# Kernel optimization log

Measured on AMD Instinct MI355X. Metric: run time of the kernel, lower is better.

## Reference

```python
"""Hybrid YOCO-style decoder trunk: DEPTH pre-norm residual layers.

Layers 0..N_A-1: differential attention (Diff-Transformer) with a shared T5
relative-position bias, followed by a SwiGLU FFN.
After the last A layer (including its FFN) one shared K/V is computed from the
residual stream; layers N_A..DEPTH-1 use stick-breaking attention (no softmax,
no positional encoding, strictly causal) against that single K/V, each with its
own query/output projections, followed by a SwiGLU FFN. Final RMSNorm.

Input  x: (BATCH, SEQ, D_MODEL) float32
Output  : (BATCH, SEQ, D_MODEL)
"""
import math
import jax, jax.numpy as jnp
from jax import lax

D_MODEL = 2048
BATCH = 2
SEQ = 8192
DEPTH = 4

N_A = DEPTH // 2
N_B = DEPTH - N_A
DIFF_HEADS = 16
DIFF_HEAD_DIM = D_MODEL // DIFF_HEADS // 2
DIFF_V_DIM = 2 * DIFF_HEAD_DIM
SB_HEADS = 16
SB_HEAD_DIM = D_MODEL // SB_HEADS
D_FF = -(-8 * D_MODEL // (3 * 256)) * 256
N_BUCKETS = 32
MAX_DISTANCE = 128
Q_BLOCK = 128
RMS_EPS = 1e-5


def rmsnorm(x, g):
    xf = x.astype(jnp.float32)
    y = xf * lax.rsqrt(jnp.mean(xf * xf, axis=-1, keepdims=True) + RMS_EPS)
    return (y * g.astype(jnp.float32)).astype(x.dtype)


def t5_bucket(rel):
    """Causal T5 bucket of distance rel = q_pos - k_pos (>= 0 where used)."""
    max_exact = N_BUCKETS // 2
    n = jnp.maximum(rel, 0)
    nf = jnp.maximum(n, 1).astype(jnp.float32)
    large = max_exact + (jnp.log(nf / max_exact) / math.log(MAX_DISTANCE / max_exact)
                         * (N_BUCKETS - max_exact)).astype(jnp.int32)
    large = jnp.minimum(large, N_BUCKETS - 1)
    return jnp.where(n < max_exact, n, large)


def lambda_init_fn(layer):
    return 0.8 - 0.6 * math.exp(-0.3 * layer)


def diff_attention(h, w_qkv, w_o, lq1, lk1, lq2, lk2, subln_g, rel_bias, lambda_init):
    B, S, _ = h.shape
    H, dh, dv = DIFF_HEADS, DIFF_HEAD_DIM, DIFF_V_DIM
    nb = S // Q_BLOCK
    qkv = h @ w_qkv
    q, k, v = jnp.split(qkv, 3, axis=-1)
    q = q.reshape(B, S, 2 * H, dh).transpose(0, 2, 1, 3) * (dh ** -0.5)
    k = k.reshape(B, S, 2 * H, dh).transpose(0, 2, 1, 3)
    v = v.reshape(B, S, H, dv).transpose(0, 2, 1, 3)
    lam = (jnp.exp(jnp.sum(lq1.astype(jnp.float32) * lk1.astype(jnp.float32)))
           - jnp.exp(jnp.sum(lq2.astype(jnp.float32) * lk2.astype(jnp.float32)))
           + lambda_init)
    k_pos = jnp.arange(S)
    qb = q.reshape(B, 2 * H, nb, Q_BLOCK, dh).transpose(2, 0, 1, 3, 4)

    def block(args):
        qi, i = args
        q_pos = i * Q_BLOCK + jnp.arange(Q_BLOCK)
        rel = q_pos[:, None] - k_pos[None, :]
        bias = jnp.transpose(rel_bias[t5_bucket(rel)], (2, 0, 1)).astype(jnp.float32)
        s = jnp.einsum('bhqd,bhkd->bhqk', qi, k).astype(jnp.float32)
        s = s.reshape(B, H, 2, Q_BLOCK, S) + bias[None, :, None]
        s = jnp.where(rel >= 0, s, -jnp.inf)
        p = jax.nn.softmax(s, axis=-1)
        a = p[:, :, 0] - lam * p[:, :, 1]
        return jnp.einsum('bhqk,bhkd->bhqd', a.astype(v.dtype), v)

    o = lax.map(block, (qb, jnp.arange(nb)))
    o = o.transpose(1, 2, 0, 3, 4).reshape(B, H, S, dv)
    o = rmsnorm(o, subln_g) * (1.0 - lambda_init)
    o = o.transpose(0, 2, 1, 3).reshape(B, S, H * dv)
    return o @ w_o


def shared_kv(h, kv_norm_g, w_kv):
    B, S, _ = h.shape
    kv = rmsnorm(h, kv_norm_g) @ w_kv
    k, v = jnp.split(kv, 2, axis=-1)
    k = k.reshape(B, S, SB_HEADS, SB_HEAD_DIM).transpose(0, 2, 1, 3)
    v = v.reshape(B, S, SB_HEADS, SB_HEAD_DIM).transpose(0, 2, 1, 3)
    return k, v


def stick_breaking(h, w_q, w_o, k, v):
    B, S, _ = h.shape
    H, dh = SB_HEADS, SB_HEAD_DIM
    nb = S // Q_BLOCK
    q = (h @ w_q).reshape(B, S, H, dh).transpose(0, 2, 1, 3) * (dh ** -0.5)
    qb = q.reshape(B, H, nb, Q_BLOCK, dh).transpose(2, 0, 1, 3, 4)
    k_pos = jnp.arange(S)

    def block(args):
        qi, i = args
        q_pos = i * Q_BLOCK + jnp.arange(Q_BLOCK)
        causal = k_pos[None, :] < q_pos[:, None]
        z = jnp.einsum('bhqd,bhkd->bhqk', qi, k).astype(jnp.float32)
        log_not = jnp.where(causal, jax.nn.log_sigmoid(-z), 0.0)
        after = lax.cumsum(log_not, axis=log_not.ndim - 1, reverse=True) - log_not
        a = jnp.where(causal, jnp.exp(jax.nn.log_sigmoid(z) + after), 0.0)
        return jnp.einsum('bhqk,bhkd->bhqd', a.astype(v.dtype), v)

    o = lax.map(block, (qb, jnp.arange(nb)))
    o = o.transpose(1, 0, 3, 2, 4).reshape(B, S, H * dh)
    return o @ w_o


def swiglu(h, w_gate, w_up, w_down):
    return (jax.nn.silu(h @ w_gate) * (h @ w_up)) @ w_down


def setup_inputs(seed: int = 0) -> dict:
    key = jax.random.key(seed)
    ks = jax.random.split(key, 20)
    D, F = D_MODEL, D_FF
    f32 = jnp.float32

    def w(k, shape, fan_in):
        return jax.random.normal(k, shape, f32) * (fan_in ** -0.5)

    def gain(k, shape):
        return 1.0 + 0.02 * jax.random.normal(k, shape, f32)

    return {
        "x": jax.random.normal(ks[0], (BATCH, SEQ, D), f32),
        "rel_bias": 0.5 * jax.random.normal(ks[1], (N_BUCKETS, DIFF_HEADS), f32),
        "attn_norm_g": gain(ks[2], (DEPTH, D)),
        "ffn_norm_g": gain(ks[3], (DEPTH, D)),
        "diff_w_qkv": w(ks[4], (N_A, D, 3 * D), D),
        "diff_w_o": w(ks[5], (N_A, D, D), D),
        "diff_lambda_q1": 0.1 * jax.random.normal(ks[6], (N_A, DIFF_HEAD_DIM), f32),
        "diff_lambda_k1": 0.1 * jax.random.normal(ks[7], (N_A, DIFF_HEAD_DIM), f32),
        "diff_lambda_q2": 0.1 * jax.random.normal(ks[8], (N_A, DIFF_HEAD_DIM), f32),
        "diff_lambda_k2": 0.1 * jax.random.normal(ks[9], (N_A, DIFF_HEAD_DIM), f32),
        "diff_subln_g": gain(ks[10], (N_A, DIFF_V_DIM)),
        "kv_norm_g": gain(ks[11], (D,)),
        "sb_w_kv": w(ks[12], (D, 2 * D), D),
        "sb_w_q": w(ks[13], (N_B, D, D), D),
        "sb_w_o": w(ks[14], (N_B, D, D), D),
        "ffn_w_gate": w(ks[15], (DEPTH, D, F), D),
        "ffn_w_up": w(ks[16], (DEPTH, D, F), D),
        "ffn_w_down": w(ks[17], (DEPTH, F, D), F),
        "final_norm_g": gain(ks[18], (D,)),
    }


def reference(x, rel_bias, attn_norm_g, ffn_norm_g, diff_w_qkv, diff_w_o,
              diff_lambda_q1, diff_lambda_k1, diff_lambda_q2, diff_lambda_k2,
              diff_subln_g, kv_norm_g, sb_w_kv, sb_w_q, sb_w_o,
              ffn_w_gate, ffn_w_up, ffn_w_down, final_norm_g):
    h = x
    k_sh = v_sh = None
    for l in range(DEPTH):
        if l == N_A:
            k_sh, v_sh = shared_kv(h, kv_norm_g, sb_w_kv)
        hn = rmsnorm(h, attn_norm_g[l])
        if l < N_A:
            mix = diff_attention(hn, diff_w_qkv[l], diff_w_o[l],
                                 diff_lambda_q1[l], diff_lambda_k1[l],
                                 diff_lambda_q2[l], diff_lambda_k2[l],
                                 diff_subln_g[l], rel_bias, lambda_init_fn(l))
        else:
            j = l - N_A
            mix = stick_breaking(hn, sb_w_q[j], sb_w_o[j], k_sh, v_sh)
        h = h + mix
        h = h + swiglu(rmsnorm(h, ffn_norm_g[l]), ffn_w_gate[l], ffn_w_up[l], ffn_w_down[l])
    return rmsnorm(h, final_norm_g)
```

## Files before the change

kernel.hip:

```cpp
#include <hip/hip_runtime.h>
#include <hip/hip_cooperative_groups.h>
#include <cstdio>
#include <cstdint>
#include <cmath>
namespace cg = cooperative_groups;
namespace pg8 {
#define PG8_LAS __attribute__((address_space(3)))
typedef unsigned short bf16_t;
typedef short bf16x8 __attribute__((ext_vector_type(8)));
typedef float f32x4 __attribute__((ext_vector_type(4)));
typedef unsigned u32x4 __attribute__((ext_vector_type(4)));
constexpr int BM = 256, BK = 64, HALF = 128, HTB = HALF * BK * 2  , STAGE_BYTES = 8 * HTB, NXCD = 8, WGM = 8;

__host__ __device__ __forceinline__ int lds_byte(int r, int c) { const int st = (r >> 4) * 2 + (c >> 5), rr = r & 15, cc = c & 31, ob = rr * 64 + cc * 2; return st * 1024 + (ob ^ (((ob >> 9) & 1) << 5)); }
__host__ __device__ __forceinline__ void stage_rc(int b, int& R, int& C) { const int st = b / 1024, sb = b % 1024, swz = sb ^ (((sb >> 9) & 1) << 5); R = (st >> 1) * 16 + swz / 64; C = (st & 1) * 32 + (swz % 64) / 2; }
__host__ __device__ __forceinline__ int perm32(int rho) { const int n = rho >> 4, i = rho & 15; return 8 * (i >> 2) + 4 * n + (i & 3); }

struct Unit { int pm, pn; };
struct Gemm { const bf16_t* A; const bf16_t* Bt; int M, N, K; };

struct StaticOrder {
    int nM, nN, nwg, G, c;
    __host__ __device__ void init(int M, int N, int G_, int c_) { nM = M / BM; nN = N / BM; nwg = nM * nN; G = G_; c = c_; }
    __host__ __device__ bool next(int i, Unit& u) const {
        const long L = (long)i * G + c; if (L >= nwg) return false;
        int wgid = (int)L; { const int q = nwg / NXCD, r = nwg % NXCD, xcd = wgid % NXCD, off = wgid / NXCD; wgid = (xcd < r ? xcd * (q + 1) : r * (q + 1) + (xcd - r) * q) + off; }
        const int nig = WGM * nN, gid = wgid / nig, fm = gid * WGM, gsz = (nM - fm) < WGM ? (nM - fm) : WGM;
        u.pm = fm + ((wgid % nig) % gsz); u.pn = (wgid % nig) / gsz; return true;
    }
    __device__ __forceinline__ void a_ready(const Unit&) const {}
    __device__ __forceinline__ void done(const Unit&) const {}
};

__device__ __forceinline__ unsigned cvt_pk_bf16(float lo, float hi) { unsigned r; asm volatile("v_cvt_pk_bf16_f32 %0, %1, %2" : "=v"(r) : "v"(lo), "v"(hi)); return r; }
typedef float f32x2 __attribute__((ext_vector_type(2)));

typedef unsigned u32x2e __attribute__((ext_vector_type(2)));
struct EpiBf16 {
    static constexpr bool PERM = true, AFTER_DRAIN = false;
    bf16_t* O; int ldc; int split_cols; size_t split_stride; float scale0;
    __device__ __forceinline__ void operator()(const f32x4 (&acc)[2][2][4][2], const Unit& u, int wr, int wc, int fr, int fq) const {
        const int row0 = u.pm * BM + wr * 64 + fr; int colt = u.pn * BM; bf16_t* base = O;
        float sc = 1.f; if (split_cols) { const int t = colt / split_cols; base += (size_t)t * split_stride; colt -= t * split_cols; if (t == 0) sc = scale0; }
        const int col0 = colt + wc * 32 + 8 * fq;
#pragma unroll
        for (int ai = 0; ai < 2; ++ai)
#pragma unroll
            for (int m = 0; m < 4; ++m) { bf16_t* rowp = base + (size_t)(row0 + ai * HALF + m * 16) * ldc + col0;
#pragma unroll
                for (int bj = 0; bj < 2; ++bj) { f32x4 v0 = acc[ai][bj][m][0] * sc, v1 = acc[ai][bj][m][1] * sc;
                    u32x4 w; w.x = cvt_pk_bf16(v0[0], v0[1]); w.y = cvt_pk_bf16(v0[2], v0[3]); w.z = cvt_pk_bf16(v1[0], v1[1]); w.w = cvt_pk_bf16(v1[2], v1[3]);
                    *(u32x4*)(rowp + bj * HALF) = w; } }
    }
};
struct EpiRes {
    static constexpr bool PERM = false, AFTER_DRAIN = false;
    const float* base; float* out; int ldc;
    __device__ __forceinline__ void operator()(const f32x4 (&acc)[2][2][4][2], const Unit& u, int wr, int wc, int fr, int fq) const {
        const int col0 = u.pn * BM + wc * 32 + 4 * fq;
#pragma unroll
        for (int ai = 0; ai < 2; ++ai)
#pragma unroll
            for (int m = 0; m < 4; ++m) { const size_t off = (size_t)(u.pm * BM + ai * HALF + wr * 64 + m * 16 + fr) * ldc + col0;
#pragma unroll
                for (int bj = 0; bj < 2; ++bj)
#pragma unroll
                    for (int n = 0; n < 2; ++n) { const f32x4 bs = *(const f32x4*)(base + off + bj * HALF + n * 16); *(f32x4*)(out + off + bj * HALF + n * 16) = bs + acc[ai][bj][m][n]; } }
    }
};
struct EpiSwiGLU {
    static constexpr bool PERM = true, AFTER_DRAIN = false;
    bf16_t* O; int ldc;
    __device__ __forceinline__ static float silu_mul(float g, float u) { return g * u * __builtin_amdgcn_rcpf(1.0f + __builtin_amdgcn_exp2f(-1.4426950408889634f * g)); }
    __device__ __forceinline__ void operator()(const f32x4 (&acc)[2][2][4][2], const Unit& u, int wr, int wc, int fr, int fq) const {
        const int row0 = u.pm * BM + wr * 64 + fr; const int col0 = u.pn * HALF + wc * 32 + 8 * fq;
#pragma unroll
        for (int ai = 0; ai < 2; ++ai)
#pragma unroll
            for (int m = 0; m < 4; ++m) { bf16_t* rowp = O + (size_t)(row0 + ai * HALF + m * 16) * ldc + col0;
                const f32x4 g0 = acc[ai][0][m][0], g1 = acc[ai][0][m][1], u0 = acc[ai][1][m][0], u1 = acc[ai][1][m][1];
                u32x4 w; w.x = cvt_pk_bf16(silu_mul(g0[0], u0[0]), silu_mul(g0[1], u0[1])); w.y = cvt_pk_bf16(silu_mul(g0[2], u0[2]), silu_mul(g0[3], u0[3]));
                w.z = cvt_pk_bf16(silu_mul(g1[0], u1[0]), silu_mul(g1[1], u1[1])); w.w = cvt_pk_bf16(silu_mul(g1[2], u1[2]), silu_mul(g1[3], u1[3]));
                *(u32x4*)rowp = w; }
    }
};

struct EpiVT {
    static constexpr bool PERM = true, AFTER_DRAIN = false;
    bf16_t* O;
    __device__ __forceinline__ void operator()(const f32x4 (&acc)[2][2][4][2], const Unit& u, int wr, int wc, int fr, int fq) const {
        const int row0 = u.pm * BM + wr * 64 + fr; const int col0 = u.pn * BM + wc * 32 + 8 * fq;
#pragma unroll
        for (int ai = 0; ai < 2; ++ai)
#pragma unroll
            for (int m = 0; m < 4; ++m) { const int ch = row0 + ai * HALF + m * 16;
#pragma unroll
                for (int bj = 0; bj < 2; ++bj) { const int col = col0 + bj * HALF; const f32x4 v0 = acc[ai][bj][m][0], v1 = acc[ai][bj][m][1];
                    u32x4 w; w.x = cvt_pk_bf16(v0[0], v0[1]); w.y = cvt_pk_bf16(v0[2], v0[3]); w.z = cvt_pk_bf16(v1[0], v1[1]); w.w = cvt_pk_bf16(v1[2], v1[3]);
                    *(u32x4*)(O + ((size_t)(col >> 6) * 2048 + ch) * 64 + (col & 63)) = w; } }
    }
};

template <class Epi, class Sched, bool ALIGN_EPI = false, bool SP2 = false>
__device__ __forceinline__ void gemm_phase(PG8_LAS unsigned char* lds, const Gemm g, const Sched& S, const Epi& E) {
    int tid_ = threadIdx.x; asm volatile("" : "+v"(tid_));
    const int tid = tid_, wid = __builtin_amdgcn_readfirstlane(tid >> 6), lane = tid & 63, wr = wid >> 2, wc = wid & 3, fr = lane & 15, fq = lane >> 4;
    const int K = g.K, nt = K / BK;
    unsigned voffA[2], voffB[2];
#pragma unroll
    for (int i = 0; i < 2; ++i) { int R, C; stage_rc(tid * 16 + i * 8192, R, C); const int Rb = Epi::PERM ? ((R & ~31) + perm32(R & 31)) : R;
        voffA[i] = (unsigned)(R * K + C) * 2u; voffB[i] = (unsigned)(Rb * K + C) * 2u; }
    const size_t kstep = (size_t)(BK * 2);
    const size_t hstep = (size_t)HALF * K * 2;
    const size_t tstep = 2 * hstep;
    const unsigned ldsw = (unsigned)wid * 1024u;
    const int aoff = lds_byte(wr * 64 + fr, fq * 8), boff = lds_byte(wc * 32 + fr, fq * 8);
#define PG8_SA(b, h) (((b) * 2 + (h)) * HTB)
#define PG8_SB(b, h) ((4 + (b) * 2 + (h)) * HTB)
#define PG8_STAGE(bufoff, gbase, voff) do { _Pragma("unroll") for (int _i = 0; _i < 2; ++_i) \
        __builtin_amdgcn_global_load_lds((const unsigned*)((const char*)(gbase) + (voff)[_i]), (PG8_LAS unsigned*)(lds + (bufoff) + ldsw + _i * 8192), 16, 0, 0); } while (0)
#define PG8_LDA(dst, b, h) do { _Pragma("unroll") for (int m = 0; m < 4; ++m) _Pragma("unroll") for (int k = 0; k < 2; ++k) dst[m][k] = *(const PG8_LAS bf16x8*)(lds + PG8_SA(b, h) + aoff + m * 2048 + k * 1024); } while (0)
#define PG8_LDB(dst, b, h) do { _Pragma("unroll") for (int n = 0; n < 2; ++n) _Pragma("unroll") for (int k = 0; k < 2; ++k) dst[n][k] = *(const PG8_LAS bf16x8*)(lds + PG8_SB(b, h) + boff + n * 2048 + k * 1024); } while (0)
#define PG8_MMA(ai, bj, At, Bt) do { __builtin_amdgcn_s_setprio(1); _Pragma("unroll") for (int m = 0; m < 4; ++m) _Pragma("unroll") for (int n = 0; n < 2; ++n) _Pragma("unroll") for (int k = 0; k < 2; ++k) \
        acc[ai][bj][m][n] = __builtin_amdgcn_mfma_f32_16x16x32_bf16(Bt[n][k], At[m][k], acc[ai][bj][m][n], 0, 0, 0); __builtin_amdgcn_s_setprio(0); } while (0)
#define PG8_WAIT_V(n) asm volatile("s_waitcnt vmcnt(" #n ")" ::: "memory")
#define PG8_WAIT_L(n) asm volatile("s_waitcnt lgkmcnt(" #n ")" ::: "memory")
#define PG8_BAR __builtin_amdgcn_s_barrier()
#define PG8_SCHED __builtin_amdgcn_sched_barrier(0)
    Unit cur, nxt; int ui = 0;
    if (!S.next(0, cur)) return;
    f32x4 acc[2][2][4][2];
#pragma unroll
    for (int a = 0; a < 2; ++a)
#pragma unroll
        for (int b = 0; b < 2; ++b)
#pragma unroll
            for (int m = 0; m < 4; ++m)
#pragma unroll
                for (int n = 0; n < 2; ++n) acc[a][b][m][n] = (f32x4){0.f, 0.f, 0.f, 0.f};
    bf16x8 At[4][2], B0[2][2], B1[2][2];
    const char* cA = (const char*)g.A + (size_t)cur.pm * tstep; const char* cB = (const char*)g.Bt + (size_t)cur.pn * tstep;
    S.a_ready(cur);
    if constexpr (SP2) {
        PG8_STAGE(PG8_SB(0, 0), cB, voffB); PG8_STAGE(PG8_SB(0, 1), cB + hstep, voffB); PG8_STAGE(PG8_SA(0, 0), cA, voffA); PG8_STAGE(PG8_SA(0, 1), cA + hstep, voffA);
        if (wr == 1) PG8_BAR;
        PG8_WAIT_V(2); PG8_BAR;
        PG8_STAGE(PG8_SB(1, 0), cB + kstep, voffB); PG8_STAGE(PG8_SA(1, 0), cA + kstep, voffA); PG8_STAGE(PG8_SB(1, 1), cB + hstep + kstep, voffB);
        PG8_WAIT_V(6); PG8_BAR;
    } else {
        PG8_STAGE(PG8_SB(0, 0), cB, voffB); PG8_STAGE(PG8_SA(0, 0), cA, voffA); PG8_STAGE(PG8_SB(0, 1), cB + hstep, voffB); PG8_STAGE(PG8_SA(0, 1), cA + hstep, voffA);
        if (wr == 1) PG8_BAR;
        PG8_WAIT_V(4); PG8_BAR;
        PG8_STAGE(PG8_SB(1, 0), cB + kstep, voffB); PG8_STAGE(PG8_SA(1, 0), cA + kstep, voffA); PG8_STAGE(PG8_SB(1, 1), cB + hstep + kstep, voffB);
        PG8_WAIT_V(6); PG8_BAR;
    }
    for (;;) {
        const bool has_next = S.next(ui + 1, nxt);
        const char* nA = has_next ? (const char*)g.A + (size_t)nxt.pm * tstep : cA; const char* nB = has_next ? (const char*)g.Bt + (size_t)nxt.pn * tstep : cB;
        for (int t = 0; t < nt; t += 2) {
            const bool last = (t == nt - 2);
            const char* a1 = cA + (size_t)(t + 1) * kstep;
            const char* a2 = last ? nA : cA + (size_t)(t + 2) * kstep; const char* b2 = last ? nB : cB + (size_t)(t + 2) * kstep;
            const char* a3 = a2 + kstep; const char* b3 = b2 + kstep;
            if (last && has_next) S.a_ready(nxt);
            if constexpr (SP2) {
            PG8_LDB(B0, 0, 0); PG8_LDB(B1, 0, 1); PG8_SCHED; PG8_LDA(At, 0, 0); PG8_STAGE(PG8_SA(1, 1), a1 + hstep, voffA);
            PG8_WAIT_V(8); PG8_WAIT_L(0); PG8_BAR; PG8_MMA(0, 0, At, B0); PG8_MMA(0, 1, At, B1); PG8_BAR; PG8_SCHED;
            PG8_LDA(At, 0, 1); PG8_STAGE(PG8_SB(0, 0), b2, voffB); PG8_STAGE(PG8_SB(0, 1), b2 + hstep, voffB); PG8_STAGE(PG8_SA(0, 0), a2, voffA);
            PG8_WAIT_V(8); PG8_WAIT_L(0); PG8_BAR; PG8_MMA(1, 0, At, B0); PG8_MMA(1, 1, At, B1); PG8_BAR; PG8_SCHED;
            PG8_LDB(B0, 1, 0); PG8_LDB(B1, 1, 1); PG8_SCHED; PG8_LDA(At, 1, 0); PG8_STAGE(PG8_SA(0, 1), a2 + hstep, voffA);
            PG8_WAIT_V(8); PG8_WAIT_L(0); PG8_BAR; PG8_MMA(0, 0, At, B0); PG8_MMA(0, 1, At, B1); PG8_BAR; PG8_SCHED;
            PG8_LDA(At, 1, 1); PG8_STAGE(PG8_SB(1, 0), b3, voffB); PG8_STAGE(PG8_SB(1, 1), b3 + hstep, voffB); PG8_STAGE(PG8_SA(1, 0), a3, voffA);
            PG8_WAIT_V(8); PG8_WAIT_L(0); PG8_BAR; PG8_MMA(1, 0, At, B0); PG8_MMA(1, 1, At, B1); PG8_BAR; PG8_SCHED;
            } else {
            PG8_LDB(B0, 0, 0); PG8_SCHED; PG8_LDA(At, 0, 0); PG8_STAGE(PG8_SA(1, 1), a1 + hstep, voffA);
            PG8_WAIT_L(8); PG8_BAR; PG8_WAIT_L(0); PG8_MMA(0, 0, At, B0); PG8_BAR; PG8_SCHED;
            PG8_LDB(B1, 0, 1); PG8_STAGE(PG8_SB(0, 0), b2, voffB);
            PG8_BAR; PG8_WAIT_L(0); PG8_MMA(0, 1, At, B1); PG8_BAR;
            PG8_LDA(At, 0, 1); PG8_STAGE(PG8_SA(0, 0), a2, voffA);
            PG8_BAR; PG8_WAIT_L(0); PG8_MMA(1, 0, At, B0); PG8_BAR; PG8_SCHED;
            PG8_STAGE(PG8_SB(0, 1), b2 + hstep, voffB);
            PG8_WAIT_V(6); PG8_BAR; PG8_MMA(1, 1, At, B1); PG8_BAR;
            PG8_LDB(B0, 1, 0); PG8_SCHED; PG8_LDA(At, 1, 0); PG8_STAGE(PG8_SA(0, 1), a2 + hstep, voffA);
            PG8_WAIT_L(8); PG8_BAR; PG8_WAIT_L(0); PG8_MMA(0, 0, At, B0); PG8_BAR; PG8_SCHED;
            PG8_LDB(B1, 1, 1); PG8_STAGE(PG8_SB(1, 0), b3, voffB);
            PG8_BAR; PG8_WAIT_L(0); PG8_MMA(0, 1, At, B1); PG8_BAR;
            PG8_LDA(At, 1, 1); PG8_STAGE(PG8_SA(1, 0), a3, voffA);
            PG8_BAR; PG8_WAIT_L(0); PG8_MMA(1, 0, At, B0); PG8_BAR; PG8_SCHED;
            PG8_STAGE(PG8_SB(1, 1), b3 + hstep, voffB);
            PG8_WAIT_V(6); PG8_BAR; PG8_MMA(1, 1, At, B1); PG8_BAR;
            }
        }
        if constexpr (ALIGN_EPI) { if (wr == 0) PG8_BAR; }
        if constexpr (!Epi::AFTER_DRAIN) { E(acc, cur, wr, wc, fr, fq); S.done(cur); }
        if (!has_next) break;
#pragma unroll
        for (int a = 0; a < 2; ++a)
#pragma unroll
            for (int b = 0; b < 2; ++b)
#pragma unroll
                for (int m = 0; m < 4; ++m)
#pragma unroll
                    for (int n = 0; n < 2; ++n) acc[a][b][m][n] = (f32x4){0.f, 0.f, 0.f, 0.f};
        cur = nxt; cA = nA; cB = nB; ++ui;
        if constexpr (ALIGN_EPI) { if (wr == 1) PG8_BAR; }
    }
    PG8_WAIT_V(0);
    if constexpr (!ALIGN_EPI) { if (wr == 0) PG8_BAR; }
    PG8_BAR;
    if constexpr (Epi::AFTER_DRAIN) { E.fused(acc, cur, wr, wc, fr, fq, lds, wid, lane); S.done(cur); }
#undef PG8_SA
#undef PG8_SB
#undef PG8_STAGE
#undef PG8_LDA
#undef PG8_LDB
#undef PG8_MMA
#undef PG8_WAIT_V
#undef PG8_WAIT_L
#undef PG8_BAR
#undef PG8_SCHED
}
}

#define LAS __attribute__((address_space(3)))
typedef unsigned short bf16;
typedef short bf16x8 __attribute__((ext_vector_type(8)));
typedef float f32x4 __attribute__((ext_vector_type(4)));
typedef float f32x16 __attribute__((ext_vector_type(16)));
typedef unsigned u32x4 __attribute__((ext_vector_type(4)));
typedef unsigned u32x2 __attribute__((ext_vector_type(2)));

constexpr int NWAVES = 8, NTHREADS = 512;
constexpr int BATCH = 2, SEQ = 8192, DM = 2048, FF = 5632, MTOK = BATCH * SEQ;
constexpr float RMS_EPS = 1e-5f;
constexpr float LOG2E = 1.4426950408889634f, LN2 = 0.6931471805599453f;
constexpr int LDS_BYTES = 147456;

constexpr size_t MiB = 1u << 20;
constexpr size_t WS_WQKV = 2 * MiB;
constexpr size_t WS_WO   = WS_WQKV + 48 * MiB;
constexpr size_t WS_WKV  = WS_WO + 16 * MiB;
constexpr size_t WS_WSQ  = WS_WKV + 16 * MiB;
constexpr size_t WS_WSO  = WS_WSQ + 16 * MiB;
constexpr size_t WS_WGU  = WS_WSO + 16 * MiB;
constexpr size_t WS_WD   = WS_WGU + 176 * MiB;
constexpr size_t WS_XN   = WS_WD + 88 * MiB;
constexpr size_t WS_BIG  = WS_XN + 64 * MiB;
constexpr size_t WS_KS   = WS_BIG + 192 * MiB;
constexpr size_t WS_VTS  = WS_KS + 64 * MiB;
constexpr size_t WS_END  = WS_VTS + 64 * MiB;

__device__ __forceinline__ int fresh_tid() { int t = threadIdx.x; asm volatile("" : "+v"(t)); return t; }
#define SWZ_XOR(v, k) __int_as_float(__builtin_amdgcn_ds_swizzle(__float_as_int(v), ((k) << 10) | 0x1f))
__device__ __forceinline__ float wave_sum(float v) {
    v += SWZ_XOR(v, 1); v += SWZ_XOR(v, 2); v += SWZ_XOR(v, 4); v += SWZ_XOR(v, 8); v += SWZ_XOR(v, 16);
    auto rr = __builtin_amdgcn_permlane32_swap(__float_as_uint(v), __float_as_uint(v), false, false);
    return __uint_as_float(rr[0]) + __uint_as_float(rr[1]);
}
__device__ __forceinline__ unsigned cvtpk(float lo, float hi) { unsigned r; asm volatile("v_cvt_pk_bf16_f32 %0, %1, %2" : "=v"(r) : "v"(lo), "v"(hi)); return r; }
__device__ __forceinline__ float swap32(float v) {
    auto rr = __builtin_amdgcn_permlane32_swap(__float_as_uint(v), __float_as_uint(v), false, false);
    return (threadIdx.x & 32) ? __uint_as_float(rr[0]) : __uint_as_float(rr[1]);
}

__device__ __forceinline__ void transpose_item(const float* W, int K, int N, bf16* WT, int mode, LAS float* scr, int item, int lane) {
    const int nblk = N / 32, kb = item / nblk, nb = item % nblk, k0 = 64 * kb, n0 = 32 * nb;
    int drow = n0;
    if (mode == 1) drow = 256 * (n0 >> 7) + (n0 & 127);
    if (mode == 2) drow = 256 * (n0 >> 7) + 128 + (n0 & 127);
#pragma unroll 8
    for (int i = 0; i < 32; ++i) { const int kk = 2 * i + (lane >> 5); scr[kk * 33 + (lane & 31)] = W[(size_t)(k0 + kk) * N + n0 + (lane & 31)]; }
    asm volatile("s_waitcnt lgkmcnt(0)" ::: "memory");
    const int c = lane & 7;
#pragma unroll
    for (int j = 0; j < 4; ++j) { const int n = (lane >> 3) + 8 * j; const LAS float* s = scr + (8 * c) * 33 + n;
        u32x4 o; o.x = cvtpk(s[0 * 33], s[1 * 33]); o.y = cvtpk(s[2 * 33], s[3 * 33]); o.z = cvtpk(s[4 * 33], s[5 * 33]); o.w = cvtpk(s[6 * 33], s[7 * 33]);
        *(u32x4*)(WT + (size_t)(drow + n) * K + k0 + 8 * c) = o; }
    asm volatile("s_waitcnt lgkmcnt(0)" ::: "memory");
}

__device__ __forceinline__ void norm_rows(const float* src, const float* g1, bf16* d1, const float* g2, bf16* d2, int gw, int ngw) {
    const int lane = fresh_tid() & 63;
    for (int m = gw; m < MTOK; m += ngw) {
        const f32x4* xr = (const f32x4*)(src + (size_t)m * DM) + lane;
        f32x4 v[8]; float s = 0.f;
#pragma unroll
        for (int j = 0; j < 8; ++j) { v[j] = xr[64 * j]; s += (v[j].x * v[j].x + v[j].y * v[j].y) + (v[j].z * v[j].z + v[j].w * v[j].w); }
        const float r = 1.0f / sqrtf(wave_sum(s) * (1.0f / DM) + RMS_EPS);
        u32x2* o1 = (u32x2*)(d1 + (size_t)m * DM) + lane;
#pragma unroll
        for (int j = 0; j < 8; ++j) { const f32x4 g = ((const f32x4*)g1)[lane + 64 * j]; u32x2 w; w.x = cvtpk(v[j].x * r * g.x, v[j].y * r * g.y); w.y = cvtpk(v[j].z * r * g.z, v[j].w * r * g.w); o1[64 * j] = w; }
        if (d2) { u32x2* o2 = (u32x2*)(d2 + (size_t)m * DM) + lane;
#pragma unroll
            for (int j = 0; j < 8; ++j) { const f32x4 g = ((const f32x4*)g2)[lane + 64 * j]; u32x2 w; w.x = cvtpk(v[j].x * r * g.x, v[j].y * r * g.y); w.y = cvtpk(v[j].z * r * g.z, v[j].w * r * g.w); o2[64 * j] = w; } }
    }
}
__device__ __forceinline__ void final_norm(float* io, const float* g1, int gw, int ngw) {
    const int lane = fresh_tid() & 63;
    for (int m = gw; m < MTOK; m += ngw) {
        f32x4* xr = (f32x4*)(io + (size_t)m * DM) + lane;
        f32x4 v[8]; float s = 0.f;
#pragma unroll
        for (int j = 0; j < 8; ++j) { v[j] = xr[64 * j]; s += (v[j].x * v[j].x + v[j].y * v[j].y) + (v[j].z * v[j].z + v[j].w * v[j].w); }
        const float r = 1.0f / sqrtf(wave_sum(s) * (1.0f / DM) + RMS_EPS);
#pragma unroll
        for (int j = 0; j < 8; ++j) { const f32x4 g = ((const f32x4*)g1)[lane + 64 * j]; xr[64 * j] = v[j] * r * g; }
    }
}

__device__ __forceinline__ int kperm(int r) { return (r & 0x13) | ((r & 4) << 1) | ((r & 8) >> 1); }
__device__ __forceinline__ int crow(int r, int hi) { return (r & 3) + 8 * (r >> 2) + 4 * hi; }

namespace dattn {
constexpr int NS = 4, STAGE = 32768, KSUB = 8192, VOFF = 16384;
constexpr int LUT_OFF = NS * STAGE;
constexpr int NUNITS = BATCH * 16 * 64;
#define DA_WAITV(n) asm volatile("s_waitcnt vmcnt(" #n ")" ::: "memory")

__device__ __forceinline__ void unit(int b, int h, int qb, const bf16* __restrict__ Q, const bf16* __restrict__ K, const bf16* __restrict__ VT, bf16* __restrict__ O,
                                     LAS unsigned char* lds, float lam, const float* __restrict__ subg, float outscale) {
    int tid_ = threadIdx.x; asm volatile("" : "+v"(tid_));
    const int tid = tid_, lane = tid & 63, r32 = lane & 31, hi = lane >> 5;
    const int wid = __builtin_amdgcn_readfirstlane(tid >> 6), c = wid & 1, rg = wid >> 1;
    const int Q0 = qb * 128, qw = Q0 + 32 * rg, q = qw + r32;
    const int NT = Q0 / 64 + 2;
    const size_t tok0 = (size_t)b * SEQ;
    const LAS float* lut = (const LAS float*)(lds + LUT_OFF);
    bf16x8 qf[4];
    { const bf16* qp = Q + (tok0 + q) * DM + (2 * h + c) * 64 + 8 * hi;
#pragma unroll
      for (int ks = 0; ks < 4; ++ks) qf[ks] = *(const bf16x8*)(qp + 16 * ks); }
    const int drow = 8 * wid + (lane >> 3), dch = (lane & 7) ^ ((drow >> 1) & 7);
    const int kgo = drow * DM + dch * 8, vgo = drow * 64 + dch * 8;
    const bf16* kgb = K + tok0 * DM + (2 * h) * 64;
    const bf16* vgb = VT + ((size_t)(b * 128) * 2048 + h * 128) * 64;
    const int dpiece = wid * 1024;
#define DA_DMA(t, st) do { const bf16* kb_ = kgb + (size_t)(t) * 64 * DM + kgo; const bf16* vb_ = vgb + (size_t)(t) * 2048 * 64 + vgo; LAS unsigned char* l_ = lds + (st) * STAGE + dpiece; \
        __builtin_amdgcn_global_load_lds((const unsigned*)kb_, (LAS unsigned*)l_, 16, 0, 0); \
        __builtin_amdgcn_global_load_lds((const unsigned*)(kb_ + 64), (LAS unsigned*)(l_ + KSUB), 16, 0, 0); \
        __builtin_amdgcn_global_load_lds((const unsigned*)vb_, (LAS unsigned*)(l_ + VOFF), 16, 0, 0); \
        __builtin_amdgcn_global_load_lds((const unsigned*)(vb_ + 64 * 64), (LAS unsigned*)(l_ + VOFF + 8192), 16, 0, 0); } while (0)
    DA_DMA(0, 0); DA_DMA(1, 1);
#pragma unroll
    for (int ks = 0; ks < 4; ++ks) asm volatile("" : "+v"(qf[ks]));
    f32x16 o[4];
#pragma unroll
    for (int i = 0; i < 4; ++i) o[i] = f32x16{};
    float m = -INFINITY, l = 0.f;
    int koffk[4], voffj[4];
    { const int kr = kperm(r32), swk = (kr >> 1) & 7, swv = (r32 >> 1) & 7;
#pragma unroll
      for (int i = 0; i < 4; ++i) { koffk[i] = c * KSUB + kr * 128 + (((2 * i + hi) ^ swk) << 4); voffj[i] = VOFF + r32 * 128 + (((2 * i + hi) ^ swv) << 4); } }
    const int grp = wid >> 2;
    bf16x8 pf[4];
#define DA_PV(tt) do { const LAS unsigned char* sv_ = lds + ((tt) & 3) * STAGE; bf16x8 va[8], vb[4], vc[4]; \
        _Pragma("unroll") for (int i = 0; i < 8; ++i) va[i] = *(const LAS bf16x8*)(sv_ + voffj[i >> 2] + (i & 3) * 4096); \
        _Pragma("unroll") for (int db = 0; db < 4; ++db) vb[db] = *(const LAS bf16x8*)(sv_ + voffj[2] + db * 4096); \
        __builtin_amdgcn_sched_barrier(0); \
        _Pragma("unroll") for (int db = 0; db < 4; ++db) o[db] = __builtin_amdgcn_mfma_f32_32x32x16_bf16(va[db], pf[0], o[db], 0, 0, 0); \
        __builtin_amdgcn_sched_barrier(0); \
        _Pragma("unroll") for (int db = 0; db < 4; ++db) vc[db] = *(const LAS bf16x8*)(sv_ + voffj[3] + db * 4096); \
        __builtin_amdgcn_sched_barrier(0); \
        _Pragma("unroll") for (int db = 0; db < 4; ++db) o[db] = __builtin_amdgcn_mfma_f32_32x32x16_bf16(va[4 + db], pf[1], o[db], 0, 0, 0); \
        _Pragma("unroll") for (int db = 0; db < 4; ++db) o[db] = __builtin_amdgcn_mfma_f32_32x32x16_bf16(vb[db], pf[2], o[db], 0, 0, 0); \
        _Pragma("unroll") for (int db = 0; db < 4; ++db) o[db] = __builtin_amdgcn_mfma_f32_32x32x16_bf16(vc[db], pf[3], o[db], 0, 0, 0); \
        __builtin_amdgcn_sched_barrier(0); } while (0)
    for (int t = 0; t <= NT; ++t) {
        const int k0 = 64 * t;
        DA_WAITV(4);
        __builtin_amdgcn_s_barrier();
        { int tn = t + 2; tn = tn < NT ? tn : NT - 1; DA_DMA(tn, (t + 2) & 3); }
        if (grp == 1 && t >= 1 && k0 - 64 <= qw + 31) DA_PV(t - 1);
        if (t < NT && k0 <= qw + 31) {
            const LAS unsigned char* st = lds + (t & 3) * STAGE;
            f32x16 p[2];
            {
                bf16x8 kf[8];
#pragma unroll
                for (int i = 0; i < 8; ++i) kf[i] = *(const LAS bf16x8*)(st + koffk[i & 3] + (i >> 2) * 4096);
                __builtin_amdgcn_sched_barrier(0);
                p[0] = __builtin_amdgcn_mfma_f32_32x32x16_bf16(kf[0], qf[0], f32x16{}, 0, 0, 0);
                p[1] = __builtin_amdgcn_mfma_f32_32x32x16_bf16(kf[4], qf[0], f32x16{}, 0, 0, 0);
#pragma unroll
                for (int ks = 1; ks < 4; ++ks) { p[0] = __builtin_amdgcn_mfma_f32_32x32x16_bf16(kf[ks], qf[ks], p[0], 0, 0, 0); p[1] = __builtin_amdgcn_mfma_f32_32x32x16_bf16(kf[4 + ks], qf[ks], p[1], 0, 0, 0); }
                __builtin_amdgcn_sched_barrier(0);
            }
            if (qw - (k0 + 63) < 128) {
#pragma unroll
                for (int kb = 0; kb < 2; ++kb)
#pragma unroll
                    for (int r = 0; r < 16; ++r) { const int key = k0 + 32 * kb + 16 * (r >> 3) + 8 * hi + (r & 7); const int rel = q - key;
                        p[kb][r] += lut[min(max(rel + 1, 0), 128)]; }
            }
            float mx = p[0][0];
#pragma unroll
            for (int r = 1; r < 16; ++r) mx = fmaxf(mx, p[0][r]);
#pragma unroll
            for (int r = 0; r < 16; ++r) mx = fmaxf(mx, p[1][r]);
            mx = fmaxf(mx, swap32(mx));
            if (__any(mx > m + 8.0f)) {
                const float mnew = fmaxf(m, mx);
                const float alpha = __builtin_amdgcn_exp2f(m - mnew);
#pragma unroll
                for (int i = 0; i < 4; ++i) o[i] *= alpha;
                l *= alpha; m = mnew;
            }
            float ls = 0.f;
#pragma unroll
            for (int kb = 0; kb < 2; ++kb)
#pragma unroll
                for (int r = 0; r < 16; ++r) { p[kb][r] = __builtin_amdgcn_exp2f(p[kb][r] - m); ls += p[kb][r]; }
            l += ls;
#pragma unroll
            for (int kb = 0; kb < 2; ++kb)
#pragma unroll
                for (int s = 0; s < 2; ++s) { u32x4 w; w.x = cvtpk(p[kb][8 * s + 0], p[kb][8 * s + 1]); w.y = cvtpk(p[kb][8 * s + 2], p[kb][8 * s + 3]);
                    w.z = cvtpk(p[kb][8 * s + 4], p[kb][8 * s + 5]); w.w = cvtpk(p[kb][8 * s + 6], p[kb][8 * s + 7]); pf[kb * 2 + s] = __builtin_bit_cast(bf16x8, w); }
            __builtin_amdgcn_sched_barrier(0);
            if (grp == 0) DA_PV(t);
        }
    }
#undef DA_PV
#undef DA_DMA
    DA_WAITV(0);
    __syncthreads();
    l += swap32(l);
    const float inv = 1.0f / l;
    LAS float* comb = (LAS float*)lds;
    if (c == 1) {
#pragma unroll
        for (int db = 0; db < 4; ++db)
#pragma unroll
            for (int r = 0; r < 16; ++r) comb[((rg * 4 + db) * 16 + r) * 64 + lane] = o[db][r] * inv;
    }
    __syncthreads();
    if (c == 0) {
        float ss = 0.f;
#pragma unroll
        for (int db = 0; db < 4; ++db)
#pragma unroll
            for (int r = 0; r < 16; ++r) { const float y = o[db][r] * inv - lam * comb[((rg * 4 + db) * 16 + r) * 64 + lane]; o[db][r] = y; ss += y * y; }
        ss += swap32(ss);
        const float rs = outscale / sqrtf(ss * (1.0f / 128.0f) + RMS_EPS);
        bf16* op = O + (tok0 + q) * DM + h * 128 + 4 * hi;
#pragma unroll
        for (int db = 0; db < 4; ++db)
#pragma unroll
            for (int j = 0; j < 4; ++j) { const f32x4 g = *(const f32x4*)(subg + 32 * db + 8 * j + 4 * hi);
                u32x2 w; w.x = cvtpk(o[db][4 * j + 0] * rs * g.x, o[db][4 * j + 1] * rs * g.y); w.y = cvtpk(o[db][4 * j + 2] * rs * g.z, o[db][4 * j + 3] * rs * g.w);
                *(u32x2*)(op + 32 * db + 8 * j) = w; }
    }
    __syncthreads();
}
}

namespace sbattn {
constexpr int NUNITS = BATCH * 16 * 256;
__device__ __forceinline__ void unit(int b, int h, int qblk, const bf16* __restrict__ Q, const bf16* __restrict__ K, const bf16* __restrict__ VT, bf16* __restrict__ O) {
    int tid_ = threadIdx.x; asm volatile("" : "+v"(tid_));
    const int lane = tid_ & 63, r32 = lane & 31, hi = lane >> 5;
    const size_t tok0 = (size_t)b * SEQ;
    const int q = qblk * 32 + r32;
    bf16x8 qf[8];
    { const bf16* qp = Q + (tok0 + q) * DM + h * 128 + 8 * hi;
#pragma unroll
      for (int ks = 0; ks < 8; ++ks) qf[ks] = *(const bf16x8*)(qp + 16 * ks);
#pragma unroll
      for (int ks = 0; ks < 8; ++ks) asm volatile("" : "+v"(qf[ks])); }
    f32x16 o[4];
#pragma unroll
    for (int i = 0; i < 4; ++i) o[i] = f32x16{};
    float carry = 0.f;
    const bf16* kbase = K + (tok0 + kperm(r32)) * DM + h * 128 + 8 * hi;
    const bf16* vbase = VT + ((size_t)(b * 128) * 2048 + h * 128 + r32) * 64 + 8 * hi;
    for (int kt = qblk; kt >= 0; --kt) {
        const int k0 = kt * 32;
        f32x16 z = f32x16{};
        { const bf16* kp = kbase + (size_t)k0 * DM;
          bf16x8 kf[8];
#pragma unroll
          for (int ks = 0; ks < 8; ++ks) kf[ks] = *(const bf16x8*)(kp + 16 * ks);
#pragma unroll
          for (int ks = 0; ks < 8; ++ks) z = __builtin_amdgcn_mfma_f32_32x32x16_bf16(kf[ks], qf[ks], z, 0, 0, 0); }
        bf16x8 vf[4][2];
#pragma unroll
        for (int db = 0; db < 4; ++db)
#pragma unroll
            for (int s = 0; s < 2; ++s) vf[db][s] = *(const bf16x8*)(vbase + ((size_t)(k0 >> 6) * 2048 + 32 * db) * 64 + (k0 & 63) + 16 * s);
        float L[16], lz[16];
        float A0 = 0.f, A1 = 0.f;
#pragma unroll
        for (int r = 0; r < 16; ++r) {
            const int key = k0 + 16 * (r >> 3) + 8 * hi + (r & 7);
            const float zz = z[r];
            const float sp = fmaxf(zz, 0.f) + LN2 * __builtin_amdgcn_logf(1.0f + __builtin_amdgcn_exp2f(-LOG2E * fabsf(zz)));
            const bool valid = key < q;
            L[r] = valid ? -sp : 0.f;
            lz[r] = valid ? (zz - sp) : -INFINITY;
            if (r < 8) A0 += L[r]; else A1 += L[r];
        }
        const float B0 = swap32(A0), B1 = swap32(A1);
        const float base0 = hi ? (B1 + A1) : (B0 + A1 + B1);
        const float base1 = hi ? 0.f : B1;
        float a[16];
        { float run = base0 + carry;
#pragma unroll
          for (int i = 7; i >= 0; --i) { a[i] = __builtin_amdgcn_exp2f(LOG2E * (lz[i] + run)); run += L[i]; }
          run = base1 + carry;
#pragma unroll
          for (int i = 15; i >= 8; --i) { a[i] = __builtin_amdgcn_exp2f(LOG2E * (lz[i] + run)); run += L[i]; } }
        carry += (A0 + A1) + (B0 + B1);
        bf16x8 pf[2];
#pragma unroll
        for (int s = 0; s < 2; ++s) { u32x4 w; w.x = cvtpk(a[8 * s + 0], a[8 * s + 1]); w.y = cvtpk(a[8 * s + 2], a[8 * s + 3]); w.z = cvtpk(a[8 * s + 4], a[8 * s + 5]); w.w = cvtpk(a[8 * s + 6], a[8 * s + 7]); pf[s] = __builtin_bit_cast(bf16x8, w); }
#pragma unroll
        for (int db = 0; db < 4; ++db)
#pragma unroll
            for (int s = 0; s < 2; ++s) o[db] = __builtin_amdgcn_mfma_f32_32x32x16_bf16(vf[db][s], pf[s], o[db], 0, 0, 0);
        if (__all(carry < -105.0f)) break;
    }
    bf16* op = O + (tok0 + q) * DM + h * 128 + 4 * hi;
#pragma unroll
    for (int db = 0; db < 4; ++db)
#pragma unroll
        for (int j = 0; j < 4; ++j) { u32x2 w; w.x = cvtpk(o[db][4 * j + 0], o[db][4 * j + 1]); w.y = cvtpk(o[db][4 * j + 2], o[db][4 * j + 3]); *(u32x2*)(op + 32 * db + 8 * j) = w; }
}
}

struct Args {
    const float* x; const float* rel_bias; const float* attn_g; const float* ffn_g; const float* w_qkv; const float* w_o;
    const float* lq1; const float* lk1; const float* lq2; const float* lk2; const float* subln_g; const float* kv_g;
    const float* w_kv; const float* w_sq; const float* w_so; const float* w_gate; const float* w_up; const float* w_down; const float* final_g;
    float* out; unsigned char* ws;
};

__global__ void __launch_bounds__(NTHREADS, 2) yoco_fwd(Args a) {
    extern __shared__ __attribute__((aligned(16))) unsigned char lds_raw[];
    cg::grid_group grid = cg::this_grid();
    LAS unsigned char* lds = (LAS unsigned char*)lds_raw;
    const int wave = __builtin_amdgcn_readfirstlane(threadIdx.x >> 6);
    const int G = gridDim.x, bx = blockIdx.x;
    const int gw = bx * NWAVES + wave, ngw = G * NWAVES;
    unsigned char* ws = a.ws;
    bf16* Wqkv_t = (bf16*)(ws + WS_WQKV); bf16* Wo_t = (bf16*)(ws + WS_WO); bf16* Wkv_t = (bf16*)(ws + WS_WKV); bf16* Wsq_t = (bf16*)(ws + WS_WSQ); bf16* Wso_t = (bf16*)(ws + WS_WSO);
    bf16* Wgu_t = (bf16*)(ws + WS_WGU); bf16* Wd_t = (bf16*)(ws + WS_WD);
    bf16* XN = (bf16*)(ws + WS_XN); bf16* QB = (bf16*)(ws + WS_BIG); bf16* KB = QB + (size_t)MTOK * DM; bf16* VTB = KB + (size_t)MTOK * DM; bf16* MID = QB; bf16* XNKV = KB;
    bf16* KS = (bf16*)(ws + WS_KS); bf16* VTS = (bf16*)(ws + WS_VTS);

    {
        LAS float* scr = (LAS float*)(lds + wave * 16384);
        const int lane = fresh_tid() & 63;
        constexpr int I_QKV = 32 * 192, I_SQ = 32 * 64, I_KV = 32 * 128, I_G = 32 * 176, I_D = 88 * 64;
        constexpr int NITEMS = 2 * I_QKV + 2 * I_SQ + I_KV + 4 * I_SQ + 4 * (2 * I_G + I_D);
        for (int it = gw; it < NITEMS; it += ngw) {
            int r = it;
            if (r < 2 * I_QKV) { const int l = r / I_QKV; transpose_item(a.w_qkv + (size_t)l * DM * 6144, DM, 6144, Wqkv_t + (size_t)l * 6144 * DM, 0, scr, r % I_QKV, lane); continue; } r -= 2 * I_QKV;
            if (r < 2 * I_SQ) { const int l = r / I_SQ; transpose_item(a.w_o + (size_t)l * DM * DM, DM, DM, Wo_t + (size_t)l * DM * DM, 0, scr, r % I_SQ, lane); continue; } r -= 2 * I_SQ;
            if (r < I_KV) { transpose_item(a.w_kv, DM, 4096, Wkv_t, 0, scr, r, lane); continue; } r -= I_KV;
            if (r < 2 * I_SQ) { const int l = r / I_SQ; transpose_item(a.w_sq + (size_t)l * DM * DM, DM, DM, Wsq_t + (size_t)l * DM * DM, 0, scr, r % I_SQ, lane); continue; } r -= 2 * I_SQ;
            if (r < 2 * I_SQ) { const int l = r / I_SQ; transpose_item(a.w_so + (size_t)l * DM * DM, DM, DM, Wso_t + (size_t)l * DM * DM, 0, scr, r % I_SQ, lane); continue; } r -= 2 * I_SQ;
            if (r < 4 * I_G) { const int l = r / I_G; transpose_item(a.w_gate + (size_t)l * DM * FF, DM, FF, Wgu_t + (size_t)l * 2 * FF * DM, 1, scr, r % I_G, lane); continue; } r -= 4 * I_G;
            if (r < 4 * I_G) { const int l = r / I_G; transpose_item(a.w_up + (size_t)l * DM * FF, DM, FF, Wgu_t + (size_t)l * 2 * FF * DM, 2, scr, r % I_G, lane); continue; } r -= 4 * I_G;
            { const int l = r / I_D; transpose_item(a.w_down + (size_t)l * FF * DM, FF, DM, Wd_t + (size_t)l * DM * FF, 0, scr, r % I_D, lane); }
        }
        norm_rows(a.x, a.attn_g, XN, nullptr, nullptr, gw, ngw);
    }
    grid.sync();

    for (int l = 0; l < 4; ++l) {
        const bool diff = l < 2;
        const float* hsrc = (l == 0) ? a.x : a.out;
        if (l > 0) {
            if (l == 2) norm_rows(a.out, a.attn_g + l * DM, XN, a.kv_g, XNKV, gw, ngw);
            else norm_rows(a.out, a.attn_g + l * DM, XN, nullptr, nullptr, gw, ngw);
            grid.sync();
        }
        {
            pg8::Gemm g{XN, diff ? Wqkv_t + (size_t)l * 6144 * DM : Wsq_t + (size_t)(l - 2) * DM * DM, MTOK, diff ? 4096 : 2048, DM};
            pg8::StaticOrder S; S.init(g.M, g.N, G, bx);
            pg8::EpiBf16 E{QB, DM, 2048, (size_t)MTOK * DM, diff ? 0.125f * LOG2E : 0.08838834764831845f};
            pg8::gemm_phase<pg8::EpiBf16, pg8::StaticOrder, true, true>(lds, g, S, E);
        }
        if (diff || l == 2) {
            pg8::Gemm g{diff ? Wqkv_t + (size_t)l * 6144 * DM + (size_t)4096 * DM : Wkv_t + (size_t)2048 * DM, diff ? XN : XNKV, DM, MTOK, DM};
            pg8::StaticOrder S; S.init(g.M, g.N, G, bx);
            pg8::EpiVT E{diff ? VTB : VTS};
            pg8::gemm_phase<pg8::EpiVT, pg8::StaticOrder, true, true>(lds, g, S, E);
        }
        if (l == 2) {
            pg8::Gemm g{XNKV, Wkv_t, MTOK, DM, DM};
            pg8::StaticOrder S; S.init(g.M, g.N, G, bx);
            pg8::EpiBf16 E{KS, DM, 0, 0, 1.f};
            pg8::gemm_phase<pg8::EpiBf16, pg8::StaticOrder, true, true>(lds, g, S, E);
        }
        grid.sync();
        if (diff) {
            const float lam_init = (l == 0) ? 0.2f : 0.35550906759f;
            float lam;
            const int tid = fresh_tid(), lane = tid & 63;
            { const float p1 = a.lq1[l * 64 + lane] * a.lk1[l * 64 + lane], p2 = a.lq2[l * 64 + lane] * a.lk2[l * 64 + lane];
              lam = expf(wave_sum(p1)) - expf(wave_sum(p2)) + lam_init; }
            int curh = -1;
            for (int i = 0;; ++i) {
                const int pos = i * G + ((i & 1) ? (G - 1 - bx) : bx);
                if (pos >= dattn::NUNITS) break;
                const int qb = 63 - pos / 32, bh = pos % 32, b = bh >> 4, h = bh & 15;
                if (h != curh) {
                    const int tl = fresh_tid();
                    if (tl < 129) { const int n = tl - 1; int bucket;
                        if (n < 16) bucket = n < 0 ? 0 : n; else { int lg = 16 + (int)(logf((float)n / 16.0f) / 2.0794415416798357f * 16.0f); bucket = lg < 31 ? lg : 31; }
                        const float v = (a.rel_bias[bucket * 16 + h] - a.rel_bias[31 * 16 + h]) * LOG2E;
                        ((LAS float*)(lds + dattn::LUT_OFF))[tl] = (n < 0) ? -INFINITY : v; }
                    curh = h;
                    __syncthreads();
                }
                dattn::unit(b, h, qb, QB, KB, VTB, XN, lds, lam, a.subln_g + l * 128, 1.0f - lam_init);
            }
        } else {
            for (int u = gw; u < sbattn::NUNITS; u += ngw) {
                const int bh = u >> 8, qblk = u & 255;
                sbattn::unit(bh >> 4, bh & 15, qblk, QB, KS, VTS, XN);
            }
        }
        grid.sync();
        {
            pg8::Gemm g{XN, diff ? Wo_t + (size_t)l * DM * DM : Wso_t + (size_t)(l - 2) * DM * DM, MTOK, DM, DM};
            pg8::StaticOrder S; S.init(g.M, g.N, G, bx);
            pg8::EpiRes E{hsrc, a.out, DM};
            pg8::gemm_phase<pg8::EpiRes, pg8::StaticOrder, true, true>(lds, g, S, E);
        }
        grid.sync();
        norm_rows(a.out, a.ffn_g + l * DM, XN, nullptr, nullptr, gw, ngw);
        grid.sync();
        {
            pg8::Gemm g{XN, Wgu_t + (size_t)l * 2 * FF * DM, MTOK, 2 * FF, DM};
            pg8::StaticOrder S; S.init(g.M, g.N, G, bx);
            pg8::EpiSwiGLU E{MID, FF};
            pg8::gemm_phase<pg8::EpiSwiGLU, pg8::StaticOrder, true, true>(lds, g, S, E);
        }
        grid.sync();
        {
            pg8::Gemm g{MID, Wd_t + (size_t)l * DM * FF, MTOK, DM, FF};
            pg8::StaticOrder S; S.init(g.M, g.N, G, bx);
            pg8::EpiRes E{a.out, a.out, DM};
            pg8::gemm_phase<pg8::EpiRes, pg8::StaticOrder, true, true>(lds, g, S, E);
        }
        grid.sync();
    }
    final_norm(a.out, a.final_g, gw, ngw);
}

extern "C" void kernel_launch(void* const* d_in, const int* in_sizes, int n_in, void* d_out, int out_size, void* d_ws, size_t ws_size, hipStream_t stream) {
    static int grid = 0;
    if (grid == 0) {
        if (n_in != 19 || ws_size < WS_END) { fprintf(stderr, "kernel_launch: unexpected inputs (%d) or workspace (%zu < %zu)\n", n_in, ws_size, (size_t)WS_END); grid = -1; return; }
        int dev = 0, cus = 0, per_cu = 0;
        hipGetDevice(&dev); hipDeviceGetAttribute(&cus, hipDeviceAttributeMultiprocessorCount, dev);
        hipFuncSetAttribute((const void*)yoco_fwd, hipFuncAttributeMaxDynamicSharedMemorySize, LDS_BYTES);
        hipOccupancyMaxActiveBlocksPerMultiprocessor(&per_cu, (const void*)yoco_fwd, NTHREADS, LDS_BYTES);
        (void)hipGetLastError();
        if (per_cu < 1) per_cu = 1;
        grid = cus * per_cu;
    }
    if (grid < 0) return;
    Args a{};
    a.x = (const float*)d_in[0]; a.rel_bias = (const float*)d_in[1]; a.attn_g = (const float*)d_in[2]; a.ffn_g = (const float*)d_in[3]; a.w_qkv = (const float*)d_in[4]; a.w_o = (const float*)d_in[5];
    a.lq1 = (const float*)d_in[6]; a.lk1 = (const float*)d_in[7]; a.lq2 = (const float*)d_in[8]; a.lk2 = (const float*)d_in[9]; a.subln_g = (const float*)d_in[10]; a.kv_g = (const float*)d_in[11];
    a.w_kv = (const float*)d_in[12]; a.w_sq = (const float*)d_in[13]; a.w_so = (const float*)d_in[14]; a.w_gate = (const float*)d_in[15]; a.w_up = (const float*)d_in[16]; a.w_down = (const float*)d_in[17]; a.final_g = (const float*)d_in[18];
    a.out = (float*)d_out; a.ws = (unsigned char*)d_ws;
    void* args[] = {&a};
    hipError_t e = hipLaunchCooperativeKernel((const void*)yoco_fwd, dim3(grid), dim3(NTHREADS), args, LDS_BYTES, stream);
    if (e != hipSuccess) fprintf(stderr, "cooperative launch failed: %s (grid %d)\n", hipGetErrorString(e), grid);
}
```

Measured before the change: 9.086 ms.

## Fold RMSNorm into GEMM epilogues, rewrite attention inner loops, use XCD barriers

Removes the standalone RMSNorm passes. Norm gains are folded into the transposed bf16 weights. The per-row sum of squares is produced inside the residual-add epilogue, and the inverse RMS is applied per row or column in the next GEMM's epilogue through an LDS table. The attention inner loops are also restructured, the sb attention gets LDS scratch, and grid.sync is replaced by a custom XCD barrier, with a memset added before launch. This cuts several full-tensor passes and grid-wide syncs, at the cost of extra workspace and precision risk from casting the unnormalized residual to bf16.

```diff
diff --git a/kernel.hip b/kernel.hip
--- a/kernel.hip
+++ b/kernel.hip
@@ -36,10 +36,24 @@
 typedef float f32x2 __attribute__((ext_vector_type(2)));
 
 typedef unsigned u32x2e __attribute__((ext_vector_type(2)));
+__device__ __forceinline__ float row_rs(const float* part, int row) {
+    const f32x4* p = (const f32x4*)(part + (size_t)row * 32); f32x4 s = p[0];
+#pragma unroll
+    for (int i = 1; i < 8; ++i) s += p[i];
+    return __builtin_amdgcn_rsqf(((s[0] + s[1]) + (s[2] + s[3])) * (1.0f / 2048.0f) + 1e-5f);
+}
+
+
+template <bool COLS, class Sched> __device__ __forceinline__ void build_rtab(PG8_LAS float* tab, const float* part, const Sched& S) {
+    int t_ = threadIdx.x; asm volatile("" : "+v"(t_));
+    Unit u;
+    for (int i = 0; i < 14 && S.next(i, u); ++i) { const int base = (COLS ? u.pn : u.pm) * BM; if (t_ < 256) tab[i * 256 + t_] = row_rs(part, base + t_); }
+    __syncthreads();
+}
 struct EpiBf16 {
     static constexpr bool PERM = true, AFTER_DRAIN = false;
-    bf16_t* O; int ldc; int split_cols; size_t split_stride; float scale0;
-    __device__ __forceinline__ void operator()(const f32x4 (&acc)[2][2][4][2], const Unit& u, int wr, int wc, int fr, int fq) const {
+    bf16_t* O; int ldc; int split_cols; size_t split_stride; float scale0; const PG8_LAS float* rtab;
+    __device__ __forceinline__ void operator()(const f32x4 (&acc)[2][2][4][2], const Unit& u, int ui, int wr, int wc, int fr, int fq) const {
         const int row0 = u.pm * BM + wr * 64 + fr; int colt = u.pn * BM; bf16_t* base = O;
         float sc = 1.f; if (split_cols) { const int t = colt / split_cols; base += (size_t)t * split_stride; colt -= t * split_cols; if (t == 0) sc = scale0; }
         const int col0 = colt + wc * 32 + 8 * fq;
@@ -47,8 +61,9 @@
         for (int ai = 0; ai < 2; ++ai)
 #pragma unroll
             for (int m = 0; m < 4; ++m) { bf16_t* rowp = base + (size_t)(row0 + ai * HALF + m * 16) * ldc + col0;
-#pragma unroll
-                for (int bj = 0; bj < 2; ++bj) { f32x4 v0 = acc[ai][bj][m][0] * sc, v1 = acc[ai][bj][m][1] * sc;
+                const float rsc = sc * rtab[ui * 256 + wr * 64 + fr + ai * HALF + m * 16];
+#pragma unroll
+                for (int bj = 0; bj < 2; ++bj) { f32x4 v0 = acc[ai][bj][m][0] * rsc, v1 = acc[ai][bj][m][1] * rsc;
                     u32x4 w; w.x = cvt_pk_bf16(v0[0], v0[1]); w.y = cvt_pk_bf16(v0[2], v0[3]); w.z = cvt_pk_bf16(v1[0], v1[1]); w.w = cvt_pk_bf16(v1[2], v1[3]);
                     *(u32x4*)(rowp + bj * HALF) = w; } }
     }
@@ -56,7 +71,7 @@
 struct EpiRes {
     static constexpr bool PERM = false, AFTER_DRAIN = false;
     const float* base; float* out; int ldc;
-    __device__ __forceinline__ void operator()(const f32x4 (&acc)[2][2][4][2], const Unit& u, int wr, int wc, int fr, int fq) const {
+    __device__ __forceinline__ void operator()(const f32x4 (&acc)[2][2][4][2], const Unit& u, int ui, int wr, int wc, int fr, int fq) const {
         const int col0 = u.pn * BM + wc * 32 + 4 * fq;
 #pragma unroll
         for (int ai = 0; ai < 2; ++ai)
@@ -70,15 +85,16 @@
 };
 struct EpiSwiGLU {
     static constexpr bool PERM = true, AFTER_DRAIN = false;
-    bf16_t* O; int ldc;
+    bf16_t* O; int ldc; const PG8_LAS float* rtab;
     __device__ __forceinline__ static float silu_mul(float g, float u) { return g * u * __builtin_amdgcn_rcpf(1.0f + __builtin_amdgcn_exp2f(-1.4426950408889634f * g)); }
-    __device__ __forceinline__ void operator()(const f32x4 (&acc)[2][2][4][2], const Unit& u, int wr, int wc, int fr, int fq) const {
+    __device__ __forceinline__ void operator()(const f32x4 (&acc)[2][2][4][2], const Unit& u, int ui, int wr, int wc, int fr, int fq) const {
         const int row0 = u.pm * BM + wr * 64 + fr; const int col0 = u.pn * HALF + wc * 32 + 8 * fq;
 #pragma unroll
         for (int ai = 0; ai < 2; ++ai)
 #pragma unroll
             for (int m = 0; m < 4; ++m) { bf16_t* rowp = O + (size_t)(row0 + ai * HALF + m * 16) * ldc + col0;
-                const f32x4 g0 = acc[ai][0][m][0], g1 = acc[ai][0][m][1], u0 = acc[ai][1][m][0], u1 = acc[ai][1][m][1];
+                const float rsc = rtab[ui * 256 + wr * 64 + fr + ai * HALF + m * 16];
+                const f32x4 g0 = acc[ai][0][m][0] * rsc, g1 = acc[ai][0][m][1] * rsc, u0 = acc[ai][1][m][0] * rsc, u1 = acc[ai][1][m][1] * rsc;
                 u32x4 w; w.x = cvt_pk_bf16(silu_mul(g0[0], u0[0]), silu_mul(g0[1], u0[1])); w.y = cvt_pk_bf16(silu_mul(g0[2], u0[2]), silu_mul(g0[3], u0[3]));
                 w.z = cvt_pk_bf16(silu_mul(g1[0], u1[0]), silu_mul(g1[1], u1[1])); w.w = cvt_pk_bf16(silu_mul(g1[2], u1[2]), silu_mul(g1[3], u1[3]));
                 *(u32x4*)rowp = w; }
@@ -87,17 +103,58 @@
 
 struct EpiVT {
     static constexpr bool PERM = true, AFTER_DRAIN = false;
-    bf16_t* O;
-    __device__ __forceinline__ void operator()(const f32x4 (&acc)[2][2][4][2], const Unit& u, int wr, int wc, int fr, int fq) const {
+    bf16_t* O; const PG8_LAS float* rtab;
+    __device__ __forceinline__ void operator()(const f32x4 (&acc)[2][2][4][2], const Unit& u, int ui, int wr, int wc, int fr, int fq) const {
         const int row0 = u.pm * BM + wr * 64 + fr; const int col0 = u.pn * BM + wc * 32 + 8 * fq;
+        f32x4 cs[2][2];
+#pragma unroll
+        for (int bj = 0; bj < 2; ++bj)
+#pragma unroll
+            for (int n = 0; n < 2; ++n) cs[bj][n] = *(const PG8_LAS f32x4*)(rtab + ui * 256 + wc * 32 + 8 * fq + bj * HALF + 4 * n);
 #pragma unroll
         for (int ai = 0; ai < 2; ++ai)
 #pragma unroll
             for (int m = 0; m < 4; ++m) { const int ch = row0 + ai * HALF + m * 16;
 #pragma unroll
-                for (int bj = 0; bj < 2; ++bj) { const int col = col0 + bj * HALF; const f32x4 v0 = acc[ai][bj][m][0], v1 = acc[ai][bj][m][1];
+                for (int bj = 0; bj < 2; ++bj) { const int col = col0 + bj * HALF; const f32x4 v0 = acc[ai][bj][m][0] * cs[bj][0], v1 = acc[ai][bj][m][1] * cs[bj][1];
                     u32x4 w; w.x = cvt_pk_bf16(v0[0], v0[1]); w.y = cvt_pk_bf16(v0[2], v0[3]); w.z = cvt_pk_bf16(v1[0], v1[1]); w.w = cvt_pk_bf16(v1[2], v1[3]);
                     *(u32x4*)(O + ((size_t)(col >> 6) * 2048 + ch) * 64 + (col & 63)) = w; } }
+    }
+};
+
+struct EpiResN {
+    static constexpr bool PERM = false, AFTER_DRAIN = false;
+    const float* base; float* out; int ldc; bf16_t* XH; float* ssq;
+    __device__ __forceinline__ void operator()(const f32x4 (&acc)[2][2][4][2], const Unit& u, int ui, int wr, int wc, int fr, int fq) const {
+        const int col0 = u.pn * BM + wc * 32 + 4 * fq; const int rowb = u.pm * BM + wr * 64 + fr;
+        f32x4 nxt[2][2];
+#pragma unroll
+        for (int bj = 0; bj < 2; ++bj)
+#pragma unroll
+            for (int n = 0; n < 2; ++n) nxt[bj][n] = *(const f32x4*)(base + (size_t)rowb * ldc + col0 + bj * HALF + n * 16);
+#pragma unroll
+        for (int g = 0; g < 8; ++g) { const int ai = g >> 2, m = g & 3; const int row = rowb + ai * HALF + m * 16; const size_t off = (size_t)row * ldc + col0;
+            f32x4 cur[2][2];
+#pragma unroll
+            for (int bj = 0; bj < 2; ++bj)
+#pragma unroll
+                for (int n = 0; n < 2; ++n) cur[bj][n] = nxt[bj][n];
+            if (g + 1 < 8) { const int row2 = rowb + ((g + 1) >> 2) * HALF + ((g + 1) & 3) * 16;
+#pragma unroll
+                for (int bj = 0; bj < 2; ++bj)
+#pragma unroll
+                    for (int n = 0; n < 2; ++n) nxt[bj][n] = *(const f32x4*)(base + (size_t)row2 * ldc + col0 + bj * HALF + n * 16); }
+            float ss = 0.f;
+#pragma unroll
+            for (int bj = 0; bj < 2; ++bj)
+#pragma unroll
+                for (int n = 0; n < 2; ++n) { const f32x4 v = cur[bj][n] + acc[ai][bj][m][n]; *(f32x4*)(out + off + bj * HALF + n * 16) = v;
+                    if (XH) { u32x2e w; w.x = cvt_pk_bf16(v[0], v[1]); w.y = cvt_pk_bf16(v[2], v[3]); *(u32x2e*)(XH + off + bj * HALF + n * 16) = w; }
+                    ss += (v[0] * v[0] + v[1] * v[1]) + (v[2] * v[2] + v[3] * v[3]); }
+            if (XH) {
+            ss += __int_as_float(__builtin_amdgcn_ds_swizzle(__float_as_int(ss), (16 << 10) | 0x1f));
+            { auto rr = __builtin_amdgcn_permlane32_swap(__float_as_uint(ss), __float_as_uint(ss), false, false); ss = __uint_as_float(rr[0]) + __uint_as_float(rr[1]); }
+            if (fq == 0) ssq[(size_t)row * 32 + u.pn * 4 + wc] = ss; } }
     }
 };
 
@@ -192,7 +249,7 @@
             }
         }
         if constexpr (ALIGN_EPI) { if (wr == 0) PG8_BAR; }
-        if constexpr (!Epi::AFTER_DRAIN) { E(acc, cur, wr, wc, fr, fq); S.done(cur); }
+        if constexpr (!Epi::AFTER_DRAIN) { E(acc, cur, ui, wr, wc, fr, fq); S.done(cur); }
         if (!has_next) break;
 #pragma unroll
         for (int a = 0; a < 2; ++a)
@@ -248,7 +305,9 @@
 constexpr size_t WS_BIG  = WS_XN + 64 * MiB;
 constexpr size_t WS_KS   = WS_BIG + 192 * MiB;
 constexpr size_t WS_VTS  = WS_KS + 64 * MiB;
-constexpr size_t WS_END  = WS_VTS + 64 * MiB;
+constexpr size_t WS_XH   = WS_VTS + 64 * MiB;
+constexpr size_t WS_SSQ  = WS_XH + 64 * MiB;
+constexpr size_t WS_END  = WS_SSQ + 18 * MiB;
 
 __device__ __forceinline__ int fresh_tid() { int t = threadIdx.x; asm volatile("" : "+v"(t)); return t; }
 #define SWZ_XOR(v, k) __int_as_float(__builtin_amdgcn_ds_swizzle(__float_as_int(v), ((k) << 10) | 0x1f))
@@ -263,18 +322,25 @@
     return (threadIdx.x & 32) ? __uint_as_float(rr[0]) : __uint_as_float(rr[1]);
 }
 
-__device__ __forceinline__ void transpose_item(const float* W, int K, int N, bf16* WT, int mode, LAS float* scr, int item, int lane) {
+__device__ __forceinline__ void transpose_item(const float* W, int K, int N, bf16* WT, int mode, LAS float* scr, int item, int lane, const float* gain = nullptr) {
     const int nblk = N / 32, kb = item / nblk, nb = item % nblk, k0 = 64 * kb, n0 = 32 * nb;
     int drow = n0;
     if (mode == 1) drow = 256 * (n0 >> 7) + (n0 & 127);
     if (mode == 2) drow = 256 * (n0 >> 7) + 128 + (n0 & 127);
-#pragma unroll 8
-    for (int i = 0; i < 32; ++i) { const int kk = 2 * i + (lane >> 5); scr[kk * 33 + (lane & 31)] = W[(size_t)(k0 + kk) * N + n0 + (lane & 31)]; }
+    {
+        f32x4 wv[8];
+#pragma unroll
+        for (int i = 0; i < 8; ++i) { const int f = i * 64 + lane; wv[i] = __builtin_nontemporal_load((const f32x4*)(W + (size_t)(k0 + (f >> 3)) * N + n0 + (f & 7) * 4)); }
+#pragma unroll
+        for (int i = 0; i < 8; ++i) { const int f = i * 64 + lane; LAS float* d = scr + (f >> 3) * 33 + (f & 7) * 4; d[0] = wv[i].x; d[1] = wv[i].y; d[2] = wv[i].z; d[3] = wv[i].w; }
+    }
     asm volatile("s_waitcnt lgkmcnt(0)" ::: "memory");
     const int c = lane & 7;
+    f32x4 ga = (f32x4){1.f, 1.f, 1.f, 1.f}, gb = ga;
+    if (gain) { ga = *(const f32x4*)(gain + k0 + 8 * c); gb = *(const f32x4*)(gain + k0 + 8 * c + 4); }
 #pragma unroll
     for (int j = 0; j < 4; ++j) { const int n = (lane >> 3) + 8 * j; const LAS float* s = scr + (8 * c) * 33 + n;
-        u32x4 o; o.x = cvtpk(s[0 * 33], s[1 * 33]); o.y = cvtpk(s[2 * 33], s[3 * 33]); o.z = cvtpk(s[4 * 33], s[5 * 33]); o.w = cvtpk(s[6 * 33], s[7 * 33]);
+        u32x4 o; o.x = cvtpk(s[0 * 33] * ga.x, s[1 * 33] * ga.y); o.y = cvtpk(s[2 * 33] * ga.z, s[3 * 33] * ga.w); o.z = cvtpk(s[4 * 33] * gb.x, s[5 * 33] * gb.y); o.w = cvtpk(s[6 * 33] * gb.z, s[7 * 33] * gb.w);
         *(u32x4*)(WT + (size_t)(drow + n) * K + k0 + 8 * c) = o; }
     asm volatile("s_waitcnt lgkmcnt(0)" ::: "memory");
 }
@@ -293,6 +359,20 @@
         if (d2) { u32x2* o2 = (u32x2*)(d2 + (size_t)m * DM) + lane;
 #pragma unroll
             for (int j = 0; j < 8; ++j) { const f32x4 g = ((const f32x4*)g2)[lane + 64 * j]; u32x2 w; w.x = cvtpk(v[j].x * r * g.x, v[j].y * r * g.y); w.y = cvtpk(v[j].z * r * g.z, v[j].w * r * g.w); o2[64 * j] = w; } }
+    }
+}
+__device__ __forceinline__ void cast_rows(const float* src, bf16* d1, float* ssq, int gw, int ngw) {
+    const int lane = fresh_tid() & 63;
+    for (int m = gw; m < MTOK; m += ngw) {
+        const f32x4* xr = (const f32x4*)(src + (size_t)m * DM) + lane;
+        f32x4 v[8]; float s = 0.f;
+#pragma unroll
+        for (int j = 0; j < 8; ++j) { v[j] = xr[64 * j]; s += (v[j].x * v[j].x + v[j].y * v[j].y) + (v[j].z * v[j].z + v[j].w * v[j].w); }
+        s = wave_sum(s);
+        u32x2* o1 = (u32x2*)(d1 + (size_t)m * DM) + lane;
+#pragma unroll
+        for (int j = 0; j < 8; ++j) { u32x2 w; w.x = cvtpk(v[j].x, v[j].y); w.y = cvtpk(v[j].z, v[j].w); o1[64 * j] = w; }
+        if (lane < 32) ssq[(size_t)m * 32 + lane] = lane == 0 ? s : 0.f;
     }
 }
 __device__ __forceinline__ void final_norm(float* io, const float* g1, int gw, int ngw) {
@@ -351,76 +431,78 @@
     { const int kr = kperm(r32), swk = (kr >> 1) & 7, swv = (r32 >> 1) & 7;
 #pragma unroll
       for (int i = 0; i < 4; ++i) { koffk[i] = c * KSUB + kr * 128 + (((2 * i + hi) ^ swk) << 4); voffj[i] = VOFF + r32 * 128 + (((2 * i + hi) ^ swv) << 4); } }
-    const int grp = wid >> 2;
-    bf16x8 pf[4];
-#define DA_PV(tt) do { const LAS unsigned char* sv_ = lds + ((tt) & 3) * STAGE; bf16x8 va[8], vb[4], vc[4]; \
-        _Pragma("unroll") for (int i = 0; i < 8; ++i) va[i] = *(const LAS bf16x8*)(sv_ + voffj[i >> 2] + (i & 3) * 4096); \
-        _Pragma("unroll") for (int db = 0; db < 4; ++db) vb[db] = *(const LAS bf16x8*)(sv_ + voffj[2] + db * 4096); \
-        __builtin_amdgcn_sched_barrier(0); \
-        _Pragma("unroll") for (int db = 0; db < 4; ++db) o[db] = __builtin_amdgcn_mfma_f32_32x32x16_bf16(va[db], pf[0], o[db], 0, 0, 0); \
-        __builtin_amdgcn_sched_barrier(0); \
-        _Pragma("unroll") for (int db = 0; db < 4; ++db) vc[db] = *(const LAS bf16x8*)(sv_ + voffj[3] + db * 4096); \
-        __builtin_amdgcn_sched_barrier(0); \
-        _Pragma("unroll") for (int db = 0; db < 4; ++db) o[db] = __builtin_amdgcn_mfma_f32_32x32x16_bf16(va[4 + db], pf[1], o[db], 0, 0, 0); \
-        _Pragma("unroll") for (int db = 0; db < 4; ++db) o[db] = __builtin_amdgcn_mfma_f32_32x32x16_bf16(vb[db], pf[2], o[db], 0, 0, 0); \
-        _Pragma("unroll") for (int db = 0; db < 4; ++db) o[db] = __builtin_amdgcn_mfma_f32_32x32x16_bf16(vc[db], pf[3], o[db], 0, 0, 0); \
-        __builtin_amdgcn_sched_barrier(0); } while (0)
-    for (int t = 0; t <= NT; ++t) {
-        const int k0 = 64 * t;
-        DA_WAITV(4);
-        __builtin_amdgcn_s_barrier();
-        { int tn = t + 2; tn = tn < NT ? tn : NT - 1; DA_DMA(tn, (t + 2) & 3); }
-        if (grp == 1 && t >= 1 && k0 - 64 <= qw + 31) DA_PV(t - 1);
-        if (t < NT && k0 <= qw + 31) {
-            const LAS unsigned char* st = lds + (t & 3) * STAGE;
-            f32x16 p[2];
-            {
-                bf16x8 kf[8];
-#pragma unroll
-                for (int i = 0; i < 8; ++i) kf[i] = *(const LAS bf16x8*)(st + koffk[i & 3] + (i >> 2) * 4096);
-                __builtin_amdgcn_sched_barrier(0);
-                p[0] = __builtin_amdgcn_mfma_f32_32x32x16_bf16(kf[0], qf[0], f32x16{}, 0, 0, 0);
-                p[1] = __builtin_amdgcn_mfma_f32_32x32x16_bf16(kf[4], qf[0], f32x16{}, 0, 0, 0);
-#pragma unroll
-                for (int ks = 1; ks < 4; ++ks) { p[0] = __builtin_amdgcn_mfma_f32_32x32x16_bf16(kf[ks], qf[ks], p[0], 0, 0, 0); p[1] = __builtin_amdgcn_mfma_f32_32x32x16_bf16(kf[4 + ks], qf[ks], p[1], 0, 0, 0); }
-                __builtin_amdgcn_sched_barrier(0);
-            }
-            if (qw - (k0 + 63) < 128) {
-#pragma unroll
-                for (int kb = 0; kb < 2; ++kb)
-#pragma unroll
-                    for (int r = 0; r < 16; ++r) { const int key = k0 + 32 * kb + 16 * (r >> 3) + 8 * hi + (r & 7); const int rel = q - key;
-                        p[kb][r] += lut[min(max(rel + 1, 0), 128)]; }
-            }
-            float mx = p[0][0];
-#pragma unroll
-            for (int r = 1; r < 16; ++r) mx = fmaxf(mx, p[0][r]);
-#pragma unroll
-            for (int r = 0; r < 16; ++r) mx = fmaxf(mx, p[1][r]);
-            mx = fmaxf(mx, swap32(mx));
-            if (__any(mx > m + 8.0f)) {
-                const float mnew = fmaxf(m, mx);
-                const float alpha = __builtin_amdgcn_exp2f(m - mnew);
-#pragma unroll
-                for (int i = 0; i < 4; ++i) o[i] *= alpha;
-                l *= alpha; m = mnew;
-            }
-            float ls = 0.f;
-#pragma unroll
-            for (int kb = 0; kb < 2; ++kb)
-#pragma unroll
-                for (int r = 0; r < 16; ++r) { p[kb][r] = __builtin_amdgcn_exp2f(p[kb][r] - m); ls += p[kb][r]; }
-            l += ls;
-#pragma unroll
-            for (int kb = 0; kb < 2; ++kb)
-#pragma unroll
-                for (int s = 0; s < 2; ++s) { u32x4 w; w.x = cvtpk(p[kb][8 * s + 0], p[kb][8 * s + 1]); w.y = cvtpk(p[kb][8 * s + 2], p[kb][8 * s + 3]);
-                    w.z = cvtpk(p[kb][8 * s + 4], p[kb][8 * s + 5]); w.w = cvtpk(p[kb][8 * s + 6], p[kb][8 * s + 7]); pf[kb * 2 + s] = __builtin_bit_cast(bf16x8, w); }
-            __builtin_amdgcn_sched_barrier(0);
-            if (grp == 0) DA_PV(t);
-        }
-    }
-#undef DA_PV
+    f32x16 pA0 = f32x16{}, pA1 = f32x16{}, pB0, pB1;
+#define SBAR() __builtin_amdgcn_sched_barrier(0)
+#define LDF(p) (*(const LAS bf16x8*)(p))
+#define GA(MF, X, B, W, L, H) do { MF; sacc += X[B]; sacc += X[B + 1]; sacc += X[B + 2]; sacc += X[B + 3]; asm volatile("" : "+v"(sacc)); W.L = cvtpk(X[B], X[B + 1]); W.H = cvtpk(X[B + 2], X[B + 3]); asm volatile("" : "+v"(W)); SBAR(); } while (0)
+#define GB(MF, X, B) do { MF; X[B] = __builtin_amdgcn_exp2f(X[B] - m); X[B + 1] = __builtin_amdgcn_exp2f(X[B + 1] - m); asm volatile("" : "+v"(X)); SBAR(); } while (0)
+#define MF32(a, b, c) __builtin_amdgcn_mfma_f32_32x32x16_bf16(a, b, c, 0, 0, 0)
+#define DA_STEP(tt, C0, C1, P0, P1) do { const int t_ = (tt), k0_ = 64 * t_; \
+        DA_WAITV(4); __builtin_amdgcn_s_barrier(); \
+        { int tn = t_ + 2; tn = tn < NT ? tn : NT - 1; DA_DMA(tn, (t_ + 2) & 3); } \
+        const LAS unsigned char* sk_ = lds + (t_ & 3) * STAGE; const LAS unsigned char* sv_ = lds + ((t_ ? t_ - 1 : 0) & 3) * STAGE; \
+        bf16x8 kf[8], va[4], vb[4]; u32x4 pw0, pw1, pw2, pw3; \
+        _Pragma("unroll") for (int i = 0; i < 8; ++i) kf[i] = LDF(sk_ + koffk[i & 3] + (i >> 2) * 4096); \
+        _Pragma("unroll") for (int db = 0; db < 4; ++db) va[db] = LDF(sv_ + voffj[0] + db * 4096); \
+        SBAR(); float sacc = 0.f; \
+        GA(C0 = MF32(kf[0], qf[0], f32x16{}), P0, 0, pw0, x, y); \
+        GA(C1 = MF32(kf[4], qf[0], f32x16{}), P0, 4, pw0, z, w); \
+        GA(C0 = MF32(kf[1], qf[1], C0), P0, 8, pw1, x, y); \
+        GA(C1 = MF32(kf[5], qf[1], C1), P0, 12, pw1, z, w); \
+        _Pragma("unroll") for (int db = 0; db < 4; ++db) vb[db] = LDF(sv_ + voffj[1] + db * 4096); \
+        GA(C0 = MF32(kf[2], qf[2], C0), P1, 0, pw2, x, y); \
+        GA(C1 = MF32(kf[6], qf[2], C1), P1, 4, pw2, z, w); \
+        GA(C0 = MF32(kf[3], qf[3], C0), P1, 8, pw3, x, y); \
+        GA(C1 = MF32(kf[7], qf[3], C1), P1, 12, pw3, z, w); \
+        l += sacc; \
+        if (qw - (k0_ + 63) < 128) { \
+            _Pragma("unroll") for (int r = 0; r < 16; ++r) { const int rel = q - (k0_ + 16 * (r >> 3) + 8 * hi + (r & 7)); \
+                C0[r] += lut[min(max(rel + 1, 0), 128)]; C1[r] += lut[min(max(rel - 31, 0), 128)]; } } \
+        float mx = C0[0]; \
+        _Pragma("unroll") for (int r = 1; r < 16; ++r) mx = fmaxf(mx, C0[r]); \
+        _Pragma("unroll") for (int r = 0; r < 16; ++r) mx = fmaxf(mx, C1[r]); \
+        mx = fmaxf(mx, swap32(mx)); \
+        bool resc = false; float alpha = 1.f; \
+        if (__any(mx > m + 8.0f)) { const float mnew = fmaxf(m, mx); alpha = __builtin_amdgcn_exp2f(m - mnew); m = mnew; resc = true; } \
+        SBAR(); \
+        const bf16x8 f0 = __builtin_bit_cast(bf16x8, pw0), f1 = __builtin_bit_cast(bf16x8, pw1), f2 = __builtin_bit_cast(bf16x8, pw2), f3 = __builtin_bit_cast(bf16x8, pw3); \
+        bf16x8 vc[4], vd[4]; \
+        GB(o[0] = MF32(va[0], f0, o[0]), C0, 0); \
+        _Pragma("unroll") for (int db = 0; db < 4; ++db) vc[db] = LDF(sv_ + voffj[2] + db * 4096); \
+        GB(o[1] = MF32(va[1], f0, o[1]), C0, 2); GB(o[2] = MF32(va[2], f0, o[2]), C0, 4); GB(o[3] = MF32(va[3], f0, o[3]), C0, 6); \
+        GB(o[0] = MF32(vb[0], f1, o[0]), C0, 8); \
+        _Pragma("unroll") for (int db = 0; db < 4; ++db) vd[db] = LDF(sv_ + voffj[3] + db * 4096); \
+        GB(o[1] = MF32(vb[1], f1, o[1]), C0, 10); GB(o[2] = MF32(vb[2], f1, o[2]), C0, 12); GB(o[3] = MF32(vb[3], f1, o[3]), C0, 14); \
+        GB(o[0] = MF32(vc[0], f2, o[0]), C1, 0); GB(o[1] = MF32(vc[1], f2, o[1]), C1, 2); GB(o[2] = MF32(vc[2], f2, o[2]), C1, 4); GB(o[3] = MF32(vc[3], f2, o[3]), C1, 6); \
+        GB(o[0] = MF32(vd[0], f3, o[0]), C1, 8); GB(o[1] = MF32(vd[1], f3, o[1]), C1, 10); GB(o[2] = MF32(vd[2], f3, o[2]), C1, 12); GB(o[3] = MF32(vd[3], f3, o[3]), C1, 14); \
+        if (resc) { _Pragma("unroll") for (int i = 0; i < 4; ++i) o[i] *= alpha; l *= alpha; } \
+    } while (0)
+    for (int t = 0; t < NT; t += 2) {
+        DA_STEP(t, pB0, pB1, pA0, pA1);
+        DA_STEP(t + 1, pA0, pA1, pB0, pB1);
+    }
+    {
+        const LAS unsigned char* sv_ = lds + ((NT - 1) & 3) * STAGE;
+        float sacc = 0.f; u32x4 pw[4];
+#pragma unroll
+        for (int r = 0; r < 16; ++r) sacc += pA0[r];
+#pragma unroll
+        for (int r = 0; r < 16; ++r) sacc += pA1[r];
+        l += sacc;
+#pragma unroll
+        for (int j = 0; j < 2; ++j) { pw[j] = (u32x4){cvtpk(pA0[8 * j], pA0[8 * j + 1]), cvtpk(pA0[8 * j + 2], pA0[8 * j + 3]), cvtpk(pA0[8 * j + 4], pA0[8 * j + 5]), cvtpk(pA0[8 * j + 6], pA0[8 * j + 7])};
+            pw[2 + j] = (u32x4){cvtpk(pA1[8 * j], pA1[8 * j + 1]), cvtpk(pA1[8 * j + 2], pA1[8 * j + 3]), cvtpk(pA1[8 * j + 4], pA1[8 * j + 5]), cvtpk(pA1[8 * j + 6], pA1[8 * j + 7])}; }
+#pragma unroll
+        for (int j = 0; j < 4; ++j) { const bf16x8 f = __builtin_bit_cast(bf16x8, pw[j]);
+#pragma unroll
+            for (int db = 0; db < 4; ++db) o[db] = MF32(LDF(sv_ + voffj[j] + db * 4096), f, o[db]); }
+    }
+#undef DA_STEP
+#undef GA
+#undef GB
+#undef MF32
+#undef LDF
+#undef SBAR
 #undef DA_DMA
     DA_WAITV(0);
     __syncthreads();
@@ -441,12 +523,13 @@
 #pragma unroll
             for (int r = 0; r < 16; ++r) { const float y = o[db][r] * inv - lam * comb[((rg * 4 + db) * 16 + r) * 64 + lane]; o[db][r] = y; ss += y * y; }
         ss += swap32(ss);
-        const float rs = outscale / sqrtf(ss * (1.0f / 128.0f) + RMS_EPS);
+        const float rs = 1.0f / sqrtf(ss * (1.0f / 128.0f) + RMS_EPS);
         bf16* op = O + (tok0 + q) * DM + h * 128 + 4 * hi;
+        const LAS float* gl = (const LAS float*)(lds + LUT_OFF + 1024);
 #pragma unroll
         for (int db = 0; db < 4; ++db)
 #pragma unroll
-            for (int j = 0; j < 4; ++j) { const f32x4 g = *(const f32x4*)(subg + 32 * db + 8 * j + 4 * hi);
+            for (int j = 0; j < 4; ++j) { const f32x4 g = *(const LAS f32x4*)(gl + 32 * db + 8 * j + 4 * hi);
                 u32x2 w; w.x = cvtpk(o[db][4 * j + 0] * rs * g.x, o[db][4 * j + 1] * rs * g.y); w.y = cvtpk(o[db][4 * j + 2] * rs * g.z, o[db][4 * j + 3] * rs * g.w);
                 *(u32x2*)(op + 32 * db + 8 * j) = w; }
     }
@@ -456,7 +539,7 @@
 
 namespace sbattn {
 constexpr int NUNITS = BATCH * 16 * 256;
-__device__ __forceinline__ void unit(int b, int h, int qblk, const bf16* __restrict__ Q, const bf16* __restrict__ K, const bf16* __restrict__ VT, bf16* __restrict__ O) {
+__device__ __forceinline__ void unit(int b, int h, int qblk, const bf16* __restrict__ Q, const bf16* __restrict__ K, const bf16* __restrict__ VT, bf16* __restrict__ O, LAS unsigned char* wl) {
     int tid_ = threadIdx.x; asm volatile("" : "+v"(tid_));
     const int lane = tid_ & 63, r32 = lane & 31, hi = lane >> 5;
     const size_t tok0 = (size_t)b * SEQ;
@@ -471,22 +554,38 @@
 #pragma unroll
     for (int i = 0; i < 4; ++i) o[i] = f32x16{};
     float carry = 0.f;
-    const bf16* kbase = K + (tok0 + kperm(r32)) * DM + h * 128 + 8 * hi;
-    const bf16* vbase = VT + ((size_t)(b * 128) * 2048 + h * 128 + r32) * 64 + 8 * hi;
+    const int kkey = lane >> 4, kch = lane & 15, vd = lane >> 2, vch = lane & 3;
+    const bf16* kg = K + (tok0 + kkey) * DM + h * 128 + kch * 8;
+    const bf16* vg = VT + ((size_t)(b * 128) * 2048 + h * 128 + vd) * 64 + vch * 8;
+    const int kr = kperm(r32);
+    int kro[8], vro[2];
+#pragma unroll
+    for (int ks = 0; ks < 8; ++ks) kro[ks] = kr * 256 + (((2 * ks + hi) ^ (kr & 15)) << 4);
+#pragma unroll
+    for (int s = 0; s < 2; ++s) vro[s] = 8192 + r32 * 64 + (((2 * s + hi) ^ ((r32 >> 2) & 3)) << 4);
     for (int kt = qblk; kt >= 0; --kt) {
         const int k0 = kt * 32;
+        u32x4 kraw[8], vraw[8];
+        { const bf16* kp = kg + (size_t)k0 * DM; const bf16* vp = vg + (size_t)(k0 >> 6) * 2048 * 64 + (k0 & 63);
+#pragma unroll
+          for (int i = 0; i < 8; ++i) kraw[i] = *(const u32x4*)(kp + (size_t)(4 * i) * DM);
+#pragma unroll
+          for (int i = 0; i < 8; ++i) vraw[i] = *(const u32x4*)(vp + (16 * i) * 64); }
+#pragma unroll
+        for (int i = 0; i < 8; ++i) { const int key = 4 * i + kkey; *(LAS u32x4*)(wl + key * 256 + ((kch ^ (key & 15)) << 4)) = kraw[i]; }
+#pragma unroll
+        for (int i = 0; i < 8; ++i) { const int d = 16 * i + vd; *(LAS u32x4*)(wl + 8192 + d * 64 + ((vch ^ ((d >> 2) & 3)) << 4)) = vraw[i]; }
         f32x16 z = f32x16{};
-        { const bf16* kp = kbase + (size_t)k0 * DM;
-          bf16x8 kf[8];
-#pragma unroll
-          for (int ks = 0; ks < 8; ++ks) kf[ks] = *(const bf16x8*)(kp + 16 * ks);
+        { bf16x8 kf[8];
+#pragma unroll
+          for (int ks = 0; ks < 8; ++ks) kf[ks] = *(const LAS bf16x8*)(wl + kro[ks]);
 #pragma unroll
           for (int ks = 0; ks < 8; ++ks) z = __builtin_amdgcn_mfma_f32_32x32x16_bf16(kf[ks], qf[ks], z, 0, 0, 0); }
         bf16x8 vf[4][2];
 #pragma unroll
         for (int db = 0; db < 4; ++db)
 #pragma unroll
-            for (int s = 0; s < 2; ++s) vf[db][s] = *(const bf16x8*)(vbase + ((size_t)(k0 >> 6) * 2048 + 32 * db) * 64 + (k0 & 63) + 16 * s);
+            for (int s = 0; s < 2; ++s) vf[db][s] = *(const LAS bf16x8*)(wl + vro[s] + db * 32 * 64);
         float L[16], lz[16];
         float A0 = 0.f, A1 = 0.f;
 #pragma unroll
@@ -527,6 +626,74 @@
 }
 }
 
+#define XB_TMO      128
+#define XB_XCNT(j)  (256  + 64 * (j))
+#define XB_XSUB(j)  (1280 + 64 * (j))
+#define XB_XGEN(j)  (2304 + 64 * (j))
+#define XB_TOP      3328
+#define XB_TOPGEN   3392
+#define XCD_BAR_WORDS 3456
+#define XB_SPIN_CAP (1u << 18)
+
+__device__ __forceinline__ unsigned xb_ld(unsigned* p)              { return __hip_atomic_load(p, __ATOMIC_RELAXED, __HIP_MEMORY_SCOPE_AGENT); }
+__device__ __forceinline__ unsigned xb_add(unsigned* p, unsigned v) { return __hip_atomic_fetch_add(p, v, __ATOMIC_RELAXED, __HIP_MEMORY_SCOPE_AGENT); }
+__device__ __forceinline__ unsigned xb_xcc_id() { return (unsigned)__builtin_amdgcn_s_getreg((3 << 11) | 20) & 0xFu; }
+#define XB_SPIN(cond, bar) do { unsigned _sp = 0; while (cond) { __builtin_amdgcn_s_sleep(1); \
+    if ((++_sp & 255u) == 0u) { if (xb_ld(&(bar)[XB_TMO])) break; if (_sp > XB_SPIN_CAP) { atomicAdd(&(bar)[XB_TMO], 1u); break; } } } } while (0)
+
+struct XcdBarrier {
+    unsigned* bar; unsigned x;
+    volatile LAS unsigned* st;
+};
+
+__device__ __forceinline__ XcdBarrier xcd_barrier_post(unsigned* bar, volatile LAS unsigned* st) {
+    XcdBarrier b; b.bar = bar; b.x = xb_xcc_id(); b.st = st;
+    if (threadIdx.x == 0) (void)xb_add(&bar[XB_XCNT(b.x)], 1u);
+    return b;
+}
+__device__ __forceinline__ void xcd_barrier_complete(unsigned* bar, unsigned x, unsigned& nloc, unsigned& nx) {
+    const unsigned G = gridDim.x * gridDim.y * gridDim.z;
+    unsigned sum, cnt, mine, sp = 0u;
+    for (;;) {
+        sum = 0u; cnt = 0u; mine = 0u;
+#pragma unroll
+        for (unsigned j = 0; j < 16; ++j) { const unsigned c = xb_ld(&bar[XB_XCNT(j)]); sum += c; cnt += (c > 0u) ? 1u : 0u; mine = (j == x) ? c : mine; }
+        if (sum == G) break;
+        __builtin_amdgcn_s_sleep(1);
+        if ((++sp & 255u) == 0u) { if (xb_ld(&bar[XB_TMO])) break; if (sp > XB_SPIN_CAP) { atomicAdd(&bar[XB_TMO], 1u); break; } }
+    }
+    nloc = mine > 0u ? mine : 1u; nx = cnt > 0u ? cnt : 1u;
+}
+
+__device__ __forceinline__ void xcd_barrier(const XcdBarrier& b) {
+    asm volatile("s_waitcnt vmcnt(0)" ::: "memory");
+    __syncthreads();
+    if (threadIdx.x == 0) {
+        unsigned* bar = b.bar;
+        __builtin_amdgcn_s_waitcnt(0);
+        unsigned nloc = b.st[0], nx = b.st[1];
+        if (nloc == 0u) { xcd_barrier_complete(bar, b.x, nloc, nx); b.st[0] = nloc; b.st[1] = nx; }
+        const unsigned old = xb_add(&bar[XB_XSUB(b.x)], 1u);
+        const unsigned gen = old / nloc;
+        if (old + 1u == (gen + 1u) * nloc) {
+            __builtin_amdgcn_fence(__ATOMIC_RELEASE, "agent");
+            asm volatile("s_waitcnt vmcnt(0)" ::: "memory");
+            const unsigned og = xb_add(&bar[XB_TOP], 1u);
+            const unsigned tg = og / nx;
+            if (og + 1u == (tg + 1u) * nx) xb_add(&bar[XB_TOPGEN], 1u);
+            else XB_SPIN(xb_ld(&bar[XB_TOPGEN]) == tg, bar);
+            __builtin_amdgcn_fence(__ATOMIC_ACQUIRE, "agent");
+            xb_add(&bar[XB_XGEN(b.x)], 1u);
+            asm volatile("s_waitcnt vmcnt(0)" ::: "memory");
+        } else {
+            XB_SPIN(xb_ld(&bar[XB_XGEN(b.x)]) == gen, bar);
+            __builtin_amdgcn_fence(__ATOMIC_ACQUIRE, "agent");
+            asm volatile("s_waitcnt vmcnt(0)" ::: "memory");
+        }
+    }
+    __syncthreads();
+}
+
 struct Args {
     const float* x; const float* rel_bias; const float* attn_g; const float* ffn_g; const float* w_qkv; const float* w_o;
     const float* lq1; const float* lk1; const float* lq2; const float* lk2; const float* subln_g; const float* kv_g;
@@ -542,10 +709,16 @@
     const int G = gridDim.x, bx = blockIdx.x;
     const int gw = bx * NWAVES + wave, ngw = G * NWAVES;
     unsigned char* ws = a.ws;
+    volatile LAS unsigned* xb_st = (volatile LAS unsigned*)(lds + 131072 + 15360);
+    if (threadIdx.x < 2) xb_st[threadIdx.x] = 0u;
+    __syncthreads();
+    const XcdBarrier xbar = xcd_barrier_post((unsigned*)(ws + 4096), xb_st);
     bf16* Wqkv_t = (bf16*)(ws + WS_WQKV); bf16* Wo_t = (bf16*)(ws + WS_WO); bf16* Wkv_t = (bf16*)(ws + WS_WKV); bf16* Wsq_t = (bf16*)(ws + WS_WSQ); bf16* Wso_t = (bf16*)(ws + WS_WSO);
     bf16* Wgu_t = (bf16*)(ws + WS_WGU); bf16* Wd_t = (bf16*)(ws + WS_WD);
-    bf16* XN = (bf16*)(ws + WS_XN); bf16* QB = (bf16*)(ws + WS_BIG); bf16* KB = QB + (size_t)MTOK * DM; bf16* VTB = KB + (size_t)MTOK * DM; bf16* MID = QB; bf16* XNKV = KB;
-    bf16* KS = (bf16*)(ws + WS_KS); bf16* VTS = (bf16*)(ws + WS_VTS);
+    bf16* XN = (bf16*)(ws + WS_XN); bf16* QB = (bf16*)(ws + WS_BIG); bf16* KB = QB + (size_t)MTOK * DM; bf16* VTB = KB + (size_t)MTOK * DM; bf16* MID = QB;
+    bf16* KS = (bf16*)(ws + WS_KS); bf16* VTS = (bf16*)(ws + WS_VTS); bf16* XH = (bf16*)(ws + WS_XH);
+    LAS float* RT = (LAS float*)(lds + 131072);
+    float* SSQ = (float*)(ws + WS_SSQ);
 
     {
         LAS float* scr = (LAS float*)(lds + wave * 16384);
@@ -554,46 +727,47 @@
         constexpr int NITEMS = 2 * I_QKV + 2 * I_SQ + I_KV + 4 * I_SQ + 4 * (2 * I_G + I_D);
         for (int it = gw; it < NITEMS; it += ngw) {
             int r = it;
-            if (r < 2 * I_QKV) { const int l = r / I_QKV; transpose_item(a.w_qkv + (size_t)l * DM * 6144, DM, 6144, Wqkv_t + (size_t)l * 6144 * DM, 0, scr, r % I_QKV, lane); continue; } r -= 2 * I_QKV;
+            if (r < 2 * I_QKV) { const int l = r / I_QKV; transpose_item(a.w_qkv + (size_t)l * DM * 6144, DM, 6144, Wqkv_t + (size_t)l * 6144 * DM, 0, scr, r % I_QKV, lane, a.attn_g + l * DM); continue; } r -= 2 * I_QKV;
             if (r < 2 * I_SQ) { const int l = r / I_SQ; transpose_item(a.w_o + (size_t)l * DM * DM, DM, DM, Wo_t + (size_t)l * DM * DM, 0, scr, r % I_SQ, lane); continue; } r -= 2 * I_SQ;
-            if (r < I_KV) { transpose_item(a.w_kv, DM, 4096, Wkv_t, 0, scr, r, lane); continue; } r -= I_KV;
-            if (r < 2 * I_SQ) { const int l = r / I_SQ; transpose_item(a.w_sq + (size_t)l * DM * DM, DM, DM, Wsq_t + (size_t)l * DM * DM, 0, scr, r % I_SQ, lane); continue; } r -= 2 * I_SQ;
+            if (r < I_KV) { transpose_item(a.w_kv, DM, 4096, Wkv_t, 0, scr, r, lane, a.kv_g); continue; } r -= I_KV;
+            if (r < 2 * I_SQ) { const int l = r / I_SQ; transpose_item(a.w_sq + (size_t)l * DM * DM, DM, DM, Wsq_t + (size_t)l * DM * DM, 0, scr, r % I_SQ, lane, a.attn_g + (2 + l) * DM); continue; } r -= 2 * I_SQ;
             if (r < 2 * I_SQ) { const int l = r / I_SQ; transpose_item(a.w_so + (size_t)l * DM * DM, DM, DM, Wso_t + (size_t)l * DM * DM, 0, scr, r % I_SQ, lane); continue; } r -= 2 * I_SQ;
-            if (r < 4 * I_G) { const int l = r / I_G; transpose_item(a.w_gate + (size_t)l * DM * FF, DM, FF, Wgu_t + (size_t)l * 2 * FF * DM, 1, scr, r % I_G, lane); continue; } r -= 4 * I_G;
-            if (r < 4 * I_G) { const int l = r / I_G; transpose_item(a.w_up + (size_t)l * DM * FF, DM, FF, Wgu_t + (size_t)l * 2 * FF * DM, 2, scr, r % I_G, lane); continue; } r -= 4 * I_G;
+            if (r < 4 * I_G) { const int l = r / I_G; transpose_item(a.w_gate + (size_t)l * DM * FF, DM, FF, Wgu_t + (size_t)l * 2 * FF * DM, 1, scr, r % I_G, lane, a.ffn_g + l * DM); continue; } r -= 4 * I_G;
+            if (r < 4 * I_G) { const int l = r / I_G; transpose_item(a.w_up + (size_t)l * DM * FF, DM, FF, Wgu_t + (size_t)l * 2 * FF * DM, 2, scr, r % I_G, lane, a.ffn_g + l * DM); continue; } r -= 4 * I_G;
             { const int l = r / I_D; transpose_item(a.w_down + (size_t)l * FF * DM, FF, DM, Wd_t + (size_t)l * DM * FF, 0, scr, r % I_D, lane); }
         }
-        norm_rows(a.x, a.attn_g, XN, nullptr, nullptr, gw, ngw);
+        cast_rows(a.x, XH, SSQ, gw, ngw);
     }
     grid.sync();
 
     for (int l = 0; l < 4; ++l) {
         const bool diff = l < 2;
         const float* hsrc = (l == 0) ? a.x : a.out;
-        if (l > 0) {
-            if (l == 2) norm_rows(a.out, a.attn_g + l * DM, XN, a.kv_g, XNKV, gw, ngw);
-            else norm_rows(a.out, a.attn_g + l * DM, XN, nullptr, nullptr, gw, ngw);
-            grid.sync();
-        }
+        const float* ssq_a = SSQ + (size_t)(2 * l) * MTOK * 32;
+        float* ssq_f = SSQ + (size_t)(2 * l + 1) * MTOK * 32;
+        float* ssq_n = SSQ + (size_t)(2 * l + 2) * MTOK * 32;
         {
-            pg8::Gemm g{XN, diff ? Wqkv_t + (size_t)l * 6144 * DM : Wsq_t + (size_t)(l - 2) * DM * DM, MTOK, diff ? 4096 : 2048, DM};
+            pg8::Gemm g{XH, diff ? Wqkv_t + (size_t)l * 6144 * DM : Wsq_t + (size_t)(l - 2) * DM * DM, MTOK, diff ? 4096 : 2048, DM};
             pg8::StaticOrder S; S.init(g.M, g.N, G, bx);
-            pg8::EpiBf16 E{QB, DM, 2048, (size_t)MTOK * DM, diff ? 0.125f * LOG2E : 0.08838834764831845f};
+            pg8::build_rtab<false>(RT, ssq_a, S);
+            pg8::EpiBf16 E{QB, DM, 2048, (size_t)MTOK * DM, diff ? 0.125f * LOG2E : 0.08838834764831845f, RT};
             pg8::gemm_phase<pg8::EpiBf16, pg8::StaticOrder, true, true>(lds, g, S, E);
         }
         if (diff || l == 2) {
-            pg8::Gemm g{diff ? Wqkv_t + (size_t)l * 6144 * DM + (size_t)4096 * DM : Wkv_t + (size_t)2048 * DM, diff ? XN : XNKV, DM, MTOK, DM};
+            pg8::Gemm g{diff ? Wqkv_t + (size_t)l * 6144 * DM + (size_t)4096 * DM : Wkv_t + (size_t)2048 * DM, XH, DM, MTOK, DM};
             pg8::StaticOrder S; S.init(g.M, g.N, G, bx);
-            pg8::EpiVT E{diff ? VTB : VTS};
+            pg8::build_rtab<true>(RT, ssq_a, S);
+            pg8::EpiVT E{diff ? VTB : VTS, RT};
             pg8::gemm_phase<pg8::EpiVT, pg8::StaticOrder, true, true>(lds, g, S, E);
         }
         if (l == 2) {
-            pg8::Gemm g{XNKV, Wkv_t, MTOK, DM, DM};
+            pg8::Gemm g{XH, Wkv_t, MTOK, DM, DM};
             pg8::StaticOrder S; S.init(g.M, g.N, G, bx);
-            pg8::EpiBf16 E{KS, DM, 0, 0, 1.f};
+            pg8::build_rtab<false>(RT, ssq_a, S);
+            pg8::EpiBf16 E{KS, DM, 0, 0, 1.f, RT};
             pg8::gemm_phase<pg8::EpiBf16, pg8::StaticOrder, true, true>(lds, g, S, E);
         }
-        grid.sync();
+        xcd_barrier(xbar);
         if (diff) {
             const float lam_init = (l == 0) ? 0.2f : 0.35550906759f;
             float lam;
@@ -601,6 +775,7 @@
             { const float p1 = a.lq1[l * 64 + lane] * a.lk1[l * 64 + lane], p2 = a.lq2[l * 64 + lane] * a.lk2[l * 64 + lane];
               lam = expf(wave_sum(p1)) - expf(wave_sum(p2)) + lam_init; }
             int curh = -1;
+            if (tid < 128) ((LAS float*)(lds + dattn::LUT_OFF + 1024))[tid] = a.subln_g[l * 128 + tid] * (1.0f - lam_init);
             for (int i = 0;; ++i) {
                 const int pos = i * G + ((i & 1) ? (G - 1 - bx) : bx);
                 if (pos >= dattn::NUNITS) break;
@@ -619,33 +794,32 @@
         } else {
             for (int u = gw; u < sbattn::NUNITS; u += ngw) {
                 const int bh = u >> 8, qblk = u & 255;
-                sbattn::unit(bh >> 4, bh & 15, qblk, QB, KS, VTS, XN);
+                sbattn::unit(bh >> 4, bh & 15, qblk, QB, KS, VTS, XN, lds + wave * 16384);
             }
         }
-        grid.sync();
+        xcd_barrier(xbar);
         {
             pg8::Gemm g{XN, diff ? Wo_t + (size_t)l * DM * DM : Wso_t + (size_t)(l - 2) * DM * DM, MTOK, DM, DM};
             pg8::StaticOrder S; S.init(g.M, g.N, G, bx);
-            pg8::EpiRes E{hsrc, a.out, DM};
-            pg8::gemm_phase<pg8::EpiRes, pg8::StaticOrder, true, true>(lds, g, S, E);
-        }
-        grid.sync();
-        norm_rows(a.out, a.ffn_g + l * DM, XN, nullptr, nullptr, gw, ngw);
-        grid.sync();
+            pg8::EpiResN E{hsrc, a.out, DM, XH, ssq_f};
+            pg8::gemm_phase<pg8::EpiResN, pg8::StaticOrder, true, true>(lds, g, S, E);
+        }
+        xcd_barrier(xbar);
         {
-            pg8::Gemm g{XN, Wgu_t + (size_t)l * 2 * FF * DM, MTOK, 2 * FF, DM};
+            pg8::Gemm g{XH, Wgu_t + (size_t)l * 2 * FF * DM, MTOK, 2 * FF, DM};
             pg8::StaticOrder S; S.init(g.M, g.N, G, bx);
-            pg8::EpiSwiGLU E{MID, FF};
+            pg8::build_rtab<false>(RT, ssq_f, S);
+            pg8::EpiSwiGLU E{MID, FF, RT};
             pg8::gemm_phase<pg8::EpiSwiGLU, pg8::StaticOrder, true, true>(lds, g, S, E);
         }
-        grid.sync();
+        xcd_barrier(xbar);
         {
             pg8::Gemm g{MID, Wd_t + (size_t)l * DM * FF, MTOK, DM, FF};
             pg8::StaticOrder S; S.init(g.M, g.N, G, bx);
-            pg8::EpiRes E{a.out, a.out, DM};
-            pg8::gemm_phase<pg8::EpiRes, pg8::StaticOrder, true, true>(lds, g, S, E);
-        }
-        grid.sync();
+            pg8::EpiResN E{a.out, a.out, DM, l < 3 ? XH : nullptr, ssq_n};
+            pg8::gemm_phase<pg8::EpiResN, pg8::StaticOrder, true, true>(lds, g, S, E);
+        }
+        xcd_barrier(xbar);
     }
     final_norm(a.out, a.final_g, gw, ngw);
 }
@@ -668,6 +842,7 @@
     a.lq1 = (const float*)d_in[6]; a.lk1 = (const float*)d_in[7]; a.lq2 = (const float*)d_in[8]; a.lk2 = (const float*)d_in[9]; a.subln_g = (const float*)d_in[10]; a.kv_g = (const float*)d_in[11];
     a.w_kv = (const float*)d_in[12]; a.w_sq = (const float*)d_in[13]; a.w_so = (const float*)d_in[14]; a.w_gate = (const float*)d_in[15]; a.w_up = (const float*)d_in[16]; a.w_down = (const float*)d_in[17]; a.final_g = (const float*)d_in[18];
     a.out = (float*)d_out; a.ws = (unsigned char*)d_ws;
+    hipMemsetAsync((char*)d_ws + 4096, 0, XCD_BAR_WORDS * 4, stream);
     void* args[] = {&a};
     hipError_t e = hipLaunchCooperativeKernel((const void*)yoco_fwd, dim3(grid), dim3(NTHREADS), args, LDS_BYTES, stream);
     if (e != hipSuccess) fprintf(stderr, "cooperative launch failed: %s (grid %d)\n", hipGetErrorString(e), grid);
```

Result: faster. 8.356 ms (-8.0%).
